# Kernel tuning notes

Hardware: AMD Instinct MI355X
Metric: run time of the kernel (lower is better)

The kernel has to match this reference:

```python
"""Hybrid interleaved backbone for a latent diffusion / flow-matching generator.

Four layers of one trunk. Layer i uses token mixer (i mod 3):
  0: bidirectional gated linear attention (GLA, chunked, low-rank data-dependent decay)
  1: windowed grouped-query attention (+-128 tokens) with a learned per-head sink logit,
     2-D axial rotary on latent tokens
  2: chunked gMLP spatial gating (128-position chunks, one 128x128 mixing matrix per channel group)
Every layer is followed by a dense SwiGLU channel mixer. All sub-layers use sandwich RMSNorm and
adaLN modulation (shift / scale / gate from SiLU(c) for latent tokens, from SiLU(c_ctx) for context).
Context tokens form an un-noised prefix processed by the same weights; they read only context,
latent tokens read context + latent.

Inputs: x (BATCH, SEQ, D_MODEL), c (BATCH, D_MODEL), ctx (BATCH, CTX_LEN, D_MODEL), c_ctx (D_MODEL,),
plus per-layer parameters. Output: latent stream (BATCH, SEQ, D_MODEL).
"""
import jax, jax.numpy as jnp
from jax import lax

D_MODEL = 2048
BATCH = 4
SEQ = 2048
DEPTH = 4

GRID_W = 64
CTX_LEN = 256
N_MIXERS = 3
EPS = 1e-6
NEG_INF = -1e30

D_FF = ((8 * D_MODEL // 3 + 255) // 256) * 256

GLA_HEADS = 4
GLA_DK = D_MODEL // 2
GLA_DV = D_MODEL
GLA_DK_HEAD = GLA_DK // GLA_HEADS
GLA_DV_HEAD = GLA_DV // GLA_HEADS
GLA_RANK = 16
GLA_TAU = 16.0
GLA_CHUNK = 64
GLA_IN = 2 * GLA_DK + 2 * GLA_DV + 2 * GLA_RANK

SWA_HEAD_DIM = 64
SWA_HEADS = D_MODEL // SWA_HEAD_DIM
SWA_KV_HEADS = 4
SWA_GROUP = SWA_HEADS // SWA_KV_HEADS
SWA_WINDOW = 128
SWA_BLOCK = 128
SWA_IN = (SWA_HEADS + 2 * SWA_KV_HEADS) * SWA_HEAD_DIM
ROPE_BASE = 10000.0

GMLP_WIDTH = D_MODEL
GMLP_CHUNK = 128
GMLP_GROUPS = 16
GMLP_GROUP_DIM = GMLP_WIDTH // GMLP_GROUPS

N_A = (DEPTH + 2) // 3
N_B = (DEPTH + 1) // 3
N_C = DEPTH // 3


F32 = jnp.float32


def rmsnorm(x, g):
    xf = x.astype(F32)
    y = xf * lax.rsqrt(jnp.mean(xf * xf, axis=-1, keepdims=True) + EPS)
    return (y * g.astype(F32)).astype(x.dtype)


def layernorm(x, g, b):
    xf = x.astype(F32)
    mu = jnp.mean(xf, axis=-1, keepdims=True)
    var = jnp.mean(jnp.square(xf - mu), axis=-1, keepdims=True)
    return ((xf - mu) * lax.rsqrt(var + EPS) * g.astype(F32) + b.astype(F32)).astype(x.dtype)


def swiglu(h, w1, w3, w2):
    return (jax.nn.silu(h @ w1) * (h @ w3)) @ w2


def axial_rope_tables(n_tokens):
    rows = n_tokens // GRID_W
    quarter = SWA_HEAD_DIM // 4
    inv_freq = ROPE_BASE ** (-jnp.arange(quarter, dtype=F32) / quarter)
    row = jnp.repeat(jnp.arange(rows), GRID_W).astype(F32)
    col = jnp.tile(jnp.arange(GRID_W), rows).astype(F32)
    ang_r = row[:, None] * inv_freq
    ang_c = col[:, None] * inv_freq
    ang = jnp.concatenate([ang_r, ang_r, ang_c, ang_c], axis=-1)
    return jnp.cos(ang), jnp.sin(ang)


def apply_axial_rope(x, cos, sin):
    half, quarter = SWA_HEAD_DIM // 2, SWA_HEAD_DIM // 4

    def rot_half(a):
        return jnp.concatenate([-a[..., quarter:], a[..., :quarter]], axis=-1)

    rot = jnp.concatenate([rot_half(x[..., :half]), rot_half(x[..., half:])], axis=-1)
    return (x * cos + rot * sin).astype(x.dtype)


def gla_chunk_scan(q, k, v, g, s0):
    B, H, T, DK = q.shape
    n = T // GLA_CHUNK

    def split(a):
        return a.reshape(B, H, n, GLA_CHUNK, a.shape[-1]).transpose(2, 0, 1, 3, 4)

    mask = jnp.tril(jnp.ones((GLA_CHUNK, GLA_CHUNK), bool))[:, :, None]

    def step(s, inp):
        qc, kc, vc, gc = inp
        b = jnp.cumsum(gc.astype(F32), axis=2)
        o_inter = jnp.einsum('bhik,bhkv->bhiv', qc * jnp.exp(b), s)
        diff = b[:, :, :, None, :] - b[:, :, None, :, :]
        decay = jnp.where(mask, jnp.exp(jnp.where(mask, diff, 0.0)), 0.0)
        att = jnp.einsum('bhik,bhjk,bhijk->bhij', qc, kc, decay)
        o_intra = jnp.einsum('bhij,bhjv->bhiv', att, vc)
        b_last = b[:, :, -1:, :]
        s_new = (jnp.exp(b_last[:, :, 0, :])[..., None] * s
                 + jnp.einsum('bhjk,bhjv->bhkv', kc * jnp.exp(b_last - b), vc))
        return s_new, o_inter + o_intra

    s_fin, o = lax.scan(step, s0, (split(q), split(k), split(v), split(g)))
    return o.transpose(1, 2, 0, 3, 4).reshape(B, H, T, v.shape[-1]), s_fin


def gla_mixer(hx, hc, w_in, wa2, ba, onorm_g, wo, need_ctx):
    B, L, _ = hx.shape
    Lc = hc.shape[1]
    h = jnp.concatenate([hc, hx], axis=1)
    T = Lc + L
    p = h @ w_in
    q, k, v, og, a_f, a_b = jnp.split(
        p, [GLA_DK, 2 * GLA_DK, 2 * GLA_DK + GLA_DV, 2 * GLA_DK + 2 * GLA_DV,
            2 * GLA_DK + 2 * GLA_DV + GLA_RANK], axis=-1)

    def heads(a):
        return a.reshape(B, T, GLA_HEADS, -1).transpose(0, 2, 1, 3)

    q = heads(q) * (GLA_DK_HEAD ** -0.5)
    k, v = heads(k), heads(v)

    def log_decay(a, d):
        return heads(jax.nn.log_sigmoid((a @ wa2[d] + ba[d]).astype(F32)) / GLA_TAU)

    g_f, g_b = log_decay(a_f, 0), log_decay(a_b, 1)
    s0 = jnp.zeros((B, GLA_HEADS, GLA_DK_HEAD, GLA_DV_HEAD), F32)
    o_f, _ = gla_chunk_scan(q, k, v, g_f, s0)

    def rev(a):
        return jnp.concatenate([jnp.flip(a[:, :, :Lc], 2), jnp.flip(a[:, :, Lc:], 2)], axis=2)

    o_b, _ = gla_chunk_scan(rev(q), rev(k), rev(v), rev(g_b), s0)
    o = o_f + rev(o_b)
    o = rmsnorm(o, onorm_g.reshape(GLA_HEADS, 1, GLA_DV_HEAD))
    o = o.transpose(0, 2, 1, 3).reshape(B, T, GLA_DV).astype(hx.dtype) * jax.nn.silu(og)
    yx = o[:, Lc:] @ wo
    yc = (o[:, :Lc] @ wo) if need_ctx else None
    return yx, yc


def sink_softmax(logits, sink):
    s = jnp.broadcast_to(sink.astype(F32).reshape(SWA_KV_HEADS, SWA_GROUP, 1, 1),
                         logits.shape[:-1] + (1,))
    return jax.nn.softmax(jnp.concatenate([s, logits], axis=-1), axis=-1)[..., 1:]


def swa_mixer(hx, hc, w_in, sink, wo, cos, sin, need_ctx):
    B, L, _ = hx.shape
    Lc = hc.shape[1]
    scale = SWA_HEAD_DIM ** -0.5
    nq, nk = SWA_HEADS * SWA_HEAD_DIM, SWA_KV_HEADS * SWA_HEAD_DIM

    def proj(h):
        p = h @ w_in
        n = h.shape[1]
        q = p[..., :nq].reshape(B, n, SWA_KV_HEADS, SWA_GROUP, SWA_HEAD_DIM)
        k = p[..., nq:nq + nk].reshape(B, n, SWA_KV_HEADS, SWA_HEAD_DIM)
        v = p[..., nq + nk:].reshape(B, n, SWA_KV_HEADS, SWA_HEAD_DIM)
        return q, k, v

    qc, kc, vc = proj(hc)
    qx, kx, vx = proj(hx)
    qx = apply_axial_rope(qx, cos[:, None, None, :], sin[:, None, None, :]) * scale
    kx = apply_axial_rope(kx, cos[:, None, :], sin[:, None, :])
    qc = qc * scale

    pad = ((0, 0), (SWA_WINDOW, SWA_WINDOW), (0, 0), (0, 0))
    kx_p, vx_p = jnp.pad(kx, pad), jnp.pad(vx, pad)
    span = SWA_BLOCK + 2 * SWA_WINDOW

    def block(j):
        start = j * SWA_BLOCK
        qb = lax.dynamic_slice_in_dim(qx, start, SWA_BLOCK, axis=1)
        kb = lax.dynamic_slice_in_dim(kx_p, start, span, axis=1)
        vb = lax.dynamic_slice_in_dim(vx_p, start, span, axis=1)
        qpos = start + jnp.arange(SWA_BLOCK)
        kpos = start - SWA_WINDOW + jnp.arange(span)
        valid = ((jnp.abs(qpos[:, None] - kpos[None, :]) <= SWA_WINDOW)
                 & (kpos[None, :] >= 0) & (kpos[None, :] < L))
        lw = jnp.where(valid, jnp.einsum('bqkgd,bskd->bkgqs', qb, kb).astype(F32), NEG_INF)
        lc = jnp.einsum('bqkgd,bskd->bkgqs', qb, kc).astype(F32)
        p = sink_softmax(jnp.concatenate([lc, lw], axis=-1), sink).astype(vb.dtype)
        return (jnp.einsum('bkgqs,bskd->bqkgd', p[..., :Lc], vc)
                + jnp.einsum('bkgqs,bskd->bqkgd', p[..., Lc:], vb))

    o = lax.map(block, jnp.arange(L // SWA_BLOCK))
    o = jnp.moveaxis(o, 0, 1).reshape(B, L, nq)
    yx = o @ wo
    yc = None
    if need_ctx:
        pc = sink_softmax(jnp.einsum('bqkgd,bskd->bkgqs', qc, kc).astype(F32), sink).astype(vc.dtype)
        oc = jnp.einsum('bkgqs,bskd->bqkgd', pc, vc).reshape(B, Lc, nq)
        yc = oc @ wo
    return yx, yc


def gmlp_mixer(h, w_in, ln_g, ln_b, ws, bs, wo):
    B, T, _ = h.shape
    p = jax.nn.gelu(h @ w_in)
    u, v = p[..., :GMLP_WIDTH], p[..., GMLP_WIDTH:]
    v = layernorm(v, ln_g, ln_b)
    vg = v.reshape(B, T // GMLP_CHUNK, GMLP_CHUNK, GMLP_GROUPS, GMLP_GROUP_DIM)
    mixed = jnp.einsum('gij,bnjgc->bnigc', ws, vg) + bs.T[None, None, :, :, None]
    return (u * mixed.reshape(B, T, GMLP_WIDTH)) @ wo


def setup_inputs(seed: int = 0) -> dict:
    key = jax.random.key(seed)
    ks = jax.random.split(key, 26)
    D, F = D_MODEL, D_FF
    nrm = jax.random.normal
    return {
        "x": nrm(ks[0], (BATCH, SEQ, D), F32),
        "c": nrm(ks[1], (BATCH, D), F32),
        "ctx": nrm(ks[2], (BATCH, CTX_LEN, D), F32),
        "c_ctx": nrm(ks[3], (D,), F32),
        "ada_w": nrm(ks[4], (DEPTH, D, 6 * D), F32) * (0.5 * D ** -0.5),
        "ada_b": nrm(ks[5], (DEPTH, 6 * D), F32) * 0.02,
        "norm_g": 1.0 + 0.05 * nrm(ks[6], (DEPTH, 4, D), F32),
        "ffn_w1": nrm(ks[7], (DEPTH, D, F), F32) * D ** -0.5,
        "ffn_w3": nrm(ks[8], (DEPTH, D, F), F32) * D ** -0.5,
        "ffn_w2": nrm(ks[9], (DEPTH, F, D), F32) * F ** -0.5,
        "gla_w_in": nrm(ks[10], (N_A, D, GLA_IN), F32) * D ** -0.5,
        "gla_wa2": nrm(ks[11], (N_A, 2, GLA_RANK, GLA_DK), F32) * GLA_RANK ** -0.5,
        "gla_ba": nrm(ks[12], (N_A, 2, GLA_DK), F32) * 0.1,
        "gla_onorm_g": 1.0 + 0.05 * nrm(ks[13], (N_A, GLA_DV), F32),
        "gla_wo": nrm(ks[14], (N_A, GLA_DV, D), F32) * GLA_DV ** -0.5,
        "attn_w_in": nrm(ks[15], (N_B, D, SWA_IN), F32) * D ** -0.5,
        "attn_sink": nrm(ks[16], (N_B, SWA_HEADS), F32) * 0.5,
        "attn_wo": nrm(ks[17], (N_B, SWA_HEADS * SWA_HEAD_DIM, D), F32) * (SWA_HEADS * SWA_HEAD_DIM) ** -0.5,
        "gmlp_w_in": nrm(ks[18], (N_C, D, 2 * GMLP_WIDTH), F32) * D ** -0.5,
        "gmlp_ln_g": 1.0 + 0.05 * nrm(ks[19], (N_C, GMLP_WIDTH), F32),
        "gmlp_ln_b": 0.02 * nrm(ks[20], (N_C, GMLP_WIDTH), F32),
        "gmlp_ws": nrm(ks[21], (N_C, GMLP_GROUPS, GMLP_CHUNK, GMLP_CHUNK), F32) * GMLP_CHUNK ** -0.5,
        "gmlp_bs": 1.0 + 0.1 * nrm(ks[22], (N_C, GMLP_GROUPS, GMLP_CHUNK), F32),
        "gmlp_wo": nrm(ks[23], (N_C, GMLP_WIDTH, D), F32) * GMLP_WIDTH ** -0.5,
    }


def reference(x, c, ctx, c_ctx, ada_w, ada_b, norm_g, ffn_w1, ffn_w3, ffn_w2,
              gla_w_in, gla_wa2, gla_ba, gla_onorm_g, gla_wo,
              attn_w_in, attn_sink, attn_wo,
              gmlp_w_in, gmlp_ln_g, gmlp_ln_b, gmlp_ws, gmlp_bs, gmlp_wo):
    L = x.shape[1]
    cos, sin = axial_rope_tables(L)
    cx = ctx
    for i in range(DEPTH):
        last = i == DEPTH - 1
        kind, slot = i % N_MIXERS, i // N_MIXERS
        mod_x = (jax.nn.silu(c) @ ada_w[i] + ada_b[i])[:, None, :]
        mod_c = (jax.nn.silu(c_ctx) @ ada_w[i] + ada_b[i])[None, None, :]
        shm, scm, gm, shf, scf, gf = jnp.split(mod_x, 6, axis=-1)
        shm_c, scm_c, gm_c, shf_c, scf_c, gf_c = jnp.split(mod_c, 6, axis=-1)

        hx = rmsnorm(x, norm_g[i, 0]) * (1.0 + scm) + shm
        hc = rmsnorm(cx, norm_g[i, 0]) * (1.0 + scm_c) + shm_c
        if kind == 0:
            yx, yc = gla_mixer(hx, hc, gla_w_in[slot], gla_wa2[slot], gla_ba[slot],
                               gla_onorm_g[slot], gla_wo[slot], not last)
        elif kind == 1:
            yx, yc = swa_mixer(hx, hc, attn_w_in[slot], attn_sink[slot], attn_wo[slot],
                               cos, sin, not last)
        else:
            gp = (gmlp_w_in[slot], gmlp_ln_g[slot], gmlp_ln_b[slot], gmlp_ws[slot],
                  gmlp_bs[slot], gmlp_wo[slot])
            yx = gmlp_mixer(hx, *gp)
            yc = None if last else gmlp_mixer(hc, *gp)
        x = x + gm * rmsnorm(yx, norm_g[i, 1])
        if not last:
            cx = cx + gm_c * rmsnorm(yc, norm_g[i, 1])

        hx = rmsnorm(x, norm_g[i, 2]) * (1.0 + scf) + shf
        x = x + gf * rmsnorm(swiglu(hx, ffn_w1[i], ffn_w3[i], ffn_w2[i]), norm_g[i, 3])
        if not last:
            hc = rmsnorm(cx, norm_g[i, 2]) * (1.0 + scf_c) + shf_c
            cx = cx + gf_c * rmsnorm(swiglu(hc, ffn_w1[i], ffn_w3[i], ffn_w2[i]), norm_g[i, 3])
    return x
```

## Files before the change

### kernel.hip

```cpp
#define MK_ONE_LAUNCH 1
#include <hip/hip_runtime.h>
#include <cstdio>
#include <cstdint>

#define LAS __attribute__((address_space(3)))
#define GAS __attribute__((address_space(1)))

namespace pg8 {
#define PG8_LAS __attribute__((address_space(3)))
typedef unsigned short bf16_t;
typedef short bf16x8 __attribute__((ext_vector_type(8)));
typedef float f32x4 __attribute__((ext_vector_type(4)));
typedef float f32x2 __attribute__((ext_vector_type(2)));
typedef unsigned u32x4 __attribute__((ext_vector_type(4)));
typedef unsigned u32x2 __attribute__((ext_vector_type(2)));
constexpr int BM = 256, BK = 64, HALF = 128, HTB = HALF * BK * 2  , STAGE_BYTES = 8 * HTB, NXCD = 8, WGM = 4;

__host__ __device__ __forceinline__ int lds_byte(int r, int c) { const int st = (r >> 4) * 2 + (c >> 5), rr = r & 15, cc = c & 31, ob = rr * 64 + cc * 2; return st * 1024 + (ob ^ (((ob >> 9) & 1) << 5)); }
__host__ __device__ __forceinline__ void stage_rc(int b, int& R, int& C) { const int st = b / 1024, sb = b % 1024, swz = sb ^ (((sb >> 9) & 1) << 5); R = (st >> 1) * 16 + swz / 64; C = (st & 1) * 32 + (swz % 64) / 2; }
__host__ __device__ __forceinline__ int perm32(int rho) { const int n = rho >> 4, i = rho & 15; return 8 * (i >> 2) + 4 * n + (i & 3); }

struct Unit { int pm, pn, k0, nt, part, tile; };
struct Gemm { const bf16_t* A; const bf16_t* Bt; int M, N, K, ldk; };

struct Sched {
    int nM, nN, nwg, G, c, skip;
    __device__ __forceinline__ void init(int nM_, int nN_, int G_, int c_, int skip_) { nM = nM_; nN = nN_; nwg = nM * nN; G = G_; c = c_; skip = skip_; one = 0; opm = 0; opn = 0; tail = 0; R = 0; Ssh = 0; Lt = 0; ktn = 0; }
    int one, opm, opn;
    int tail, R, Ssh, Lt, ktn;
    __device__ __forceinline__ void set_tail(int nt_total) { R = nwg / G; Lt = nwg - R * G; tail = 0; Ssh = 0; ktn = 0;
        if (Lt > 0) { const int q = G / Lt; Ssh = q >= 4 ? 2 : (q >= 2 ? 1 : 0); if (Ssh > 0 && ((nt_total >> Ssh) & 1) == 0 && ((nt_total >> Ssh) << Ssh) == nt_total) { tail = 1; ktn = nt_total >> Ssh; } } }
    __device__ __forceinline__ void init_one(bool valid, int pm_, int pn_) { nM = nN = nwg = G = c = skip = 0; tail = 0; R = 0; Ssh = 0; Lt = 0; ktn = 0; one = valid ? 1 : -1; opm = pm_; opn = pn_; }
    __device__ __forceinline__ bool next(int i, Unit& u) const {
        u.k0 = 0; u.nt = 0; u.part = -1; u.tile = 0;
        if (one) { if (one < 0 || i > 0) return false; u.pm = opm; u.pn = opn; return true; }
        long L = (long)i * G + c;
        if (tail && i >= R) { if (i > R || c >= (Lt << Ssh)) return false; u.tile = c >> Ssh; u.part = c & ((1 << Ssh) - 1); u.nt = ktn; u.k0 = u.part * ktn * BK; L = (long)R * G + u.tile; }
        if (L >= nwg) return false;
        int wgid = (int)L; { const int q = nwg / NXCD, r = nwg % NXCD, xcd = wgid % NXCD, off = wgid / NXCD; wgid = (xcd < r ? xcd * (q + 1) : r * (q + 1) + (xcd - r) * q) + off; }
        const int nig = WGM * nN, gid = wgid / nig, fm = gid * WGM, gsz = (nM - fm) < WGM ? (nM - fm) : WGM;
        int pm = fm + ((wgid % nig) % gsz); u.pn = (wgid % nig) / gsz;
        if (skip) pm = pm + (pm >> 3) + 1;
        u.pm = pm; return true;
    }
    __device__ __forceinline__ void a_ready(const Unit&) const {}
    __device__ __forceinline__ void done(const Unit&) const {}
};

typedef __bf16 bf16x2_t __attribute__((ext_vector_type(2)));
__device__ __forceinline__ unsigned cvt_pk_bf16(float lo, float hi) { const f32x2 v = {lo, hi}; const bf16x2_t b = __builtin_convertvector(v, bf16x2_t); return __builtin_bit_cast(unsigned, b); }
__device__ __forceinline__ float silu_f(float x) { return x * __builtin_amdgcn_rcpf(1.0f + __builtin_amdgcn_exp2f(-1.44269504f * x)); }
__device__ __forceinline__ float gelu_tanh_f(float x) { const float z = 0.7978845608f * (x + 0.044715f * x * x * x); return x * __builtin_amdgcn_rcpf(1.0f + __builtin_amdgcn_exp2f(-2.88539008f * z)); }
__device__ __forceinline__ u32x4 pack8(const f32x4& a, const f32x4& b) { u32x4 w; w.x = cvt_pk_bf16(a[0], a[1]); w.y = cvt_pk_bf16(a[2], a[3]); w.z = cvt_pk_bf16(b[0], b[1]); w.w = cvt_pk_bf16(b[2], b[3]); return w; }
__device__ __forceinline__ u32x2 pack4(const f32x4& a) { u32x2 w; w.x = cvt_pk_bf16(a[0], a[1]); w.y = cvt_pk_bf16(a[2], a[3]); return w; }

struct EpiF32 {
    static constexpr bool PERM = false, AFTER_DRAIN = false, SPLITK = false;
    float* C; int ldc;
    __device__ __forceinline__ void operator()(const f32x4 (&acc)[2][2][4][2], const Unit& u, int wr, int wc, int fr, int fq) const {
        const int row0 = u.pm * BM + wr * 64 + fr, col0 = u.pn * BM + wc * 32 + 4 * fq;
#pragma unroll
        for (int ai = 0; ai < 2; ++ai)
#pragma unroll
            for (int m = 0; m < 4; ++m) { float* rowp = C + (size_t)(row0 + ai * HALF + m * 16) * ldc + col0;
#pragma unroll
                for (int bj = 0; bj < 2; ++bj)
#pragma unroll
                    for (int n = 0; n < 2; ++n) *(f32x4*)(rowp + bj * HALF + n * 16) = acc[ai][bj][m][n]; }
    }
};
struct EpiY {
    static constexpr bool PERM = true, AFTER_DRAIN = false, SPLITK = false;
    bf16_t* Y; float* P; int ldc;
    __device__ __forceinline__ void operator()(const f32x4 (&acc)[2][2][4][2], const Unit& u, int wr, int wc, int fr, int fq) const {
        const int row0 = u.pm * BM + wr * 64 + fr, col0 = u.pn * BM + wc * 32 + 8 * fq;
        if (P) {
#pragma unroll
            for (int ai = 0; ai < 2; ++ai)
#pragma unroll
                for (int m = 0; m < 4; ++m) { float* rowp = P + (ptrdiff_t)(row0 + ai * HALF + m * 16) * ldc + col0;
#pragma unroll
                    for (int bj = 0; bj < 2; ++bj) { *(f32x4*)(rowp + bj * HALF) = acc[ai][bj][m][0]; *(f32x4*)(rowp + bj * HALF + 4) = acc[ai][bj][m][1]; } }
        } else {
#pragma unroll
            for (int ai = 0; ai < 2; ++ai)
#pragma unroll
                for (int m = 0; m < 4; ++m) { bf16_t* rowp = Y + (size_t)(row0 + ai * HALF + m * 16) * ldc + col0;
#pragma unroll
                    for (int bj = 0; bj < 2; ++bj) *(u32x4*)(rowp + bj * HALF) = pack8(acc[ai][bj][m][0], acc[ai][bj][m][1]); }
        }
    }
};
struct EpiUp {
    static constexpr bool PERM = true, AFTER_DRAIN = false, SPLITK = true;
    bf16_t* H; int ldc;
    unsigned* cnt; unsigned char* P; PG8_LAS unsigned* flag; int S;
    __device__ __forceinline__ bool combine(f32x4 (&acc)[2][2][4][2], const Unit& u, int tid) const {
        const __amdgpu_buffer_rsrc_t rs = __builtin_amdgcn_make_buffer_rsrc(P, 0, 32 << 20, 0x00020000);
        const unsigned tile0 = (unsigned)(u.tile * S) * (16u * 8192u), lane_off = (unsigned)tid * 16u;
        { const unsigned off = tile0 + (unsigned)u.part * (16u * 8192u) + lane_off;
#pragma unroll
          for (int ai = 0; ai < 2; ++ai)
#pragma unroll
              for (int bj = 0; bj < 2; ++bj)
#pragma unroll
                  for (int m = 0; m < 4; ++m) __builtin_amdgcn_raw_buffer_store_b128(pack8(acc[ai][bj][m][0], acc[ai][bj][m][1]), rs, (int)(off + (unsigned)((ai * 2 + bj) * 4 + m) * 8192u), 0, 16); }
        asm volatile("s_waitcnt vmcnt(0)" ::: "memory");
        __builtin_amdgcn_s_barrier();
        if (tid == 0) {
            const unsigned old = __hip_atomic_fetch_add(cnt + u.tile, 1u, __ATOMIC_RELAXED, __HIP_MEMORY_SCOPE_AGENT);
            const unsigned lastw = (old == (unsigned)(S - 1)) ? 1u : 0u;
            if (lastw) { __builtin_amdgcn_fence(__ATOMIC_ACQUIRE, "agent"); asm volatile("s_waitcnt vmcnt(0)" ::: "memory"); }
            *(volatile PG8_LAS unsigned*)flag = lastw;
            asm volatile("s_waitcnt lgkmcnt(0)" ::: "memory");
        }
        __builtin_amdgcn_s_barrier();
        asm volatile("" ::: "memory");
        const unsigned lastw = *(volatile PG8_LAS unsigned*)flag;
        if (!__builtin_amdgcn_readfirstlane(lastw)) return false;
#pragma unroll
        for (int ai = 0; ai < 2; ++ai)
#pragma unroll
            for (int bj = 0; bj < 2; ++bj)
#pragma unroll
                for (int m = 0; m < 4; ++m) { acc[ai][bj][m][0] = (f32x4){0.f, 0.f, 0.f, 0.f}; acc[ai][bj][m][1] = (f32x4){0.f, 0.f, 0.f, 0.f}; }
        const unsigned char* pb = P + tile0 + lane_off;
#pragma unroll 1
        for (int sl = 0; sl < S; ++sl) {
#pragma unroll
            for (int ai = 0; ai < 2; ++ai) {
                u32x4 w[8];
#pragma unroll
                for (int q = 0; q < 8; ++q) w[q] = *(const GAS u32x4*)(pb + (size_t)(ai * 8 + q) * 8192);
#pragma unroll
                for (int q = 0; q < 8; ++q) { const int bj = q >> 2, m = q & 3;
                    acc[ai][bj][m][0] += (f32x4){__builtin_bit_cast(float, w[q].x << 16), __builtin_bit_cast(float, w[q].x & 0xffff0000u), __builtin_bit_cast(float, w[q].y << 16), __builtin_bit_cast(float, w[q].y & 0xffff0000u)};
                    acc[ai][bj][m][1] += (f32x4){__builtin_bit_cast(float, w[q].z << 16), __builtin_bit_cast(float, w[q].z & 0xffff0000u), __builtin_bit_cast(float, w[q].w << 16), __builtin_bit_cast(float, w[q].w & 0xffff0000u)}; }
            }
            pb += 16 * 8192;
        }
        return true;
    }
    __device__ __forceinline__ void operator()(const f32x4 (&acc)[2][2][4][2], const Unit& u, int wr, int wc, int fr, int fq) const {
        const int row0 = u.pm * BM + wr * 64 + fr, col0 = u.pn * HALF + wc * 32 + 8 * fq;
#pragma unroll
        for (int ai = 0; ai < 2; ++ai)
#pragma unroll
            for (int m = 0; m < 4; ++m) { bf16_t* rowp = H + (size_t)(row0 + ai * HALF + m * 16) * ldc + col0;
                f32x4 v0, v1;
#pragma unroll
                for (int j = 0; j < 4; ++j) { v0[j] = silu_f(acc[ai][0][m][0][j]) * acc[ai][1][m][0][j]; v1[j] = silu_f(acc[ai][0][m][1][j]) * acc[ai][1][m][1][j]; }
                *(u32x4*)rowp = pack8(v0, v1); }
    }
};
struct EpiGlaIn {
    static constexpr bool PERM = true, AFTER_DRAIN = false, SPLITK = false;
    bf16_t *Q, *K, *V, *OG; float* A32;
    __device__ __forceinline__ void operator()(const f32x4 (&acc)[2][2][4][2], const Unit& u, int wr, int wc, int fr, int fq) const {
        const int row0 = u.pm * BM + wr * 64 + fr, pn = u.pn;
        if (pn == 24) {
            if (wc == 0) {
#pragma unroll
                for (int ai = 0; ai < 2; ++ai)
#pragma unroll
                    for (int m = 0; m < 4; ++m) { float* ap = A32 + (size_t)(row0 + ai * HALF + m * 16) * 32 + 8 * fq; *(f32x4*)ap = acc[ai][0][m][0]; *(f32x4*)(ap + 4) = acc[ai][0][m][1]; }
            }
            return;
        }
        bf16_t* base; int ldc, colt; float sc = 1.0f; bool act = false;
        if (pn < 4) { base = Q; ldc = 1024; colt = pn * BM; sc = 0.0625f; }
        else if (pn < 8) { base = K; ldc = 1024; colt = (pn - 4) * BM; }
        else if (pn < 16) { base = V; ldc = 2048; colt = (pn - 8) * BM; }
        else { base = OG; ldc = 2048; colt = (pn - 16) * BM; act = true; }
        const int col0 = colt + wc * 32 + 8 * fq;
#pragma unroll
        for (int ai = 0; ai < 2; ++ai)
#pragma unroll
            for (int m = 0; m < 4; ++m) { bf16_t* rowp = base + (size_t)(row0 + ai * HALF + m * 16) * ldc + col0;
#pragma unroll
                for (int bj = 0; bj < 2; ++bj) { f32x4 v0 = acc[ai][bj][m][0] * sc, v1 = acc[ai][bj][m][1] * sc;
                    if (act) {
#pragma unroll
                        for (int j = 0; j < 4; ++j) { v0[j] = silu_f(v0[j]); v1[j] = silu_f(v1[j]); } }
                    *(u32x4*)(rowp + bj * HALF) = pack8(v0, v1); } }
    }
};
struct EpiSwaIn {
    static constexpr bool PERM = false, AFTER_DRAIN = false, SPLITK = false;
    bf16_t *SQ, *SK, *SV; const float* ropeC; const float* ropeS;
    __device__ __forceinline__ void operator()(const f32x4 (&acc)[2][2][4][2], const Unit& u, int wr, int wc, int fr, int fq) const {
        const int row0 = u.pm * BM + wr * 64 + fr, pn = u.pn;
        bf16_t* base; int ldc, colt; float sc = 1.0f; const bool rope = true;
        if (pn < 8) { base = SQ; ldc = 2048; colt = pn * BM; sc = 0.125f * 1.4426950408889634f; }
        else if (pn == 8) { base = SK; ldc = 256; colt = 0; }
        else {
#pragma unroll
            for (int ai = 0; ai < 2; ++ai)
#pragma unroll
                for (int m = 0; m < 4; ++m) { const int row = row0 + ai * HALF + m * 16, b = row / 2304, t = row - b * 2304;
#pragma unroll
                    for (int bj = 0; bj < 2; ++bj)
#pragma unroll
                        for (int n = 0; n < 2; ++n) { const int c0 = bj * HALF + wc * 32 + n * 16 + 4 * fq; const u32x2 w = pack4(acc[ai][bj][m][n]);
                            bf16_t* vp = SV + ((size_t)(b * 4 + (c0 >> 6)) * 64 + (c0 & 63)) * 2304 + t;
                            vp[0] = (bf16_t)(w.x & 0xffffu); vp[2304] = (bf16_t)(w.x >> 16); vp[2 * 2304] = (bf16_t)(w.y & 0xffffu); vp[3 * 2304] = (bf16_t)(w.y >> 16); } }
            return;
        }
        const int col0 = colt + wc * 32 + 4 * fq, half = wc & 1;
#pragma unroll
        for (int ai = 0; ai < 2; ++ai)
#pragma unroll
            for (int m = 0; m < 4; ++m) { const int row = row0 + ai * HALF + m * 16, t = row % 2304; bf16_t* rowp = base + (size_t)row * ldc + col0;
                f32x4 cs = (f32x4){1.f, 1.f, 1.f, 1.f}, sn = (f32x4){0.f, 0.f, 0.f, 0.f};
                if (rope && t >= 256) { const int tl = t - 256, pos = half ? (tl & 63) : (tl >> 6); cs = *(const f32x4*)(ropeC + pos * 16 + 4 * fq); sn = *(const f32x4*)(ropeS + pos * 16 + 4 * fq); }
#pragma unroll
                for (int bj = 0; bj < 2; ++bj) { const f32x4 x0 = acc[ai][bj][m][0], x1 = acc[ai][bj][m][1];
                    const f32x4 o0 = (x0 * cs - x1 * sn) * sc, o1 = (x1 * cs + x0 * sn) * sc;
                    *(u32x2*)(rowp + bj * HALF) = pack4(o0); *(u32x2*)(rowp + bj * HALF + 16) = pack4(o1); } }
    }
};
struct EpiGmlpIn {
    static constexpr bool PERM = true, AFTER_DRAIN = false, SPLITK = false;
    bf16_t *U, *V;
    __device__ __forceinline__ void operator()(const f32x4 (&acc)[2][2][4][2], const Unit& u, int wr, int wc, int fr, int fq) const {
        const int row0 = u.pm * BM + wr * 64 + fr, pn = u.pn;
        bf16_t* base = pn < 8 ? U : V; const int col0 = (pn & 7) * BM + wc * 32 + 8 * fq;
#pragma unroll
        for (int ai = 0; ai < 2; ++ai)
#pragma unroll
            for (int m = 0; m < 4; ++m) { bf16_t* rowp = base + (size_t)(row0 + ai * HALF + m * 16) * 2048 + col0;
#pragma unroll
                for (int bj = 0; bj < 2; ++bj) { f32x4 v0, v1;
#pragma unroll
                    for (int j = 0; j < 4; ++j) { v0[j] = gelu_tanh_f(acc[ai][bj][m][0][j]); v1[j] = gelu_tanh_f(acc[ai][bj][m][1][j]); }
                    *(u32x4*)(rowp + bj * HALF) = pack8(v0, v1); } }
    }
};

template <class Epi, class Sched, bool ALIGN_EPI = false, bool SP2 = false>
__device__ __forceinline__ void gemm_phase(PG8_LAS unsigned char* lds, const Gemm g, const Sched& S, const Epi& E) {
    int tid_l = threadIdx.x; asm volatile("" : "+v"(tid_l));
    const int tid = tid_l, wid = __builtin_amdgcn_readfirstlane(tid >> 6), lane = tid & 63, wr = wid >> 2, wc = wid & 3, fr = lane & 15, fq = lane >> 4;
    const int K = g.K, nt = K / BK, LDK = g.ldk;
    unsigned voffA[2], voffB[2];
#pragma unroll
    for (int i = 0; i < 2; ++i) { int R, C; stage_rc(tid * 16 + i * 8192, R, C); const int Rb = Epi::PERM ? ((R & ~31) + perm32(R & 31)) : R;
        voffA[i] = (unsigned)(R * LDK + C) * 2u; voffB[i] = (unsigned)(Rb * LDK + C) * 2u; }
    const size_t kstep = (size_t)(BK * 2);
    const size_t hstep = (size_t)HALF * LDK * 2;
    const size_t tstep = 2 * hstep;
    const unsigned ldsw = (unsigned)wid * 1024u;
    const int aoff = lds_byte(wr * 64 + fr, fq * 8), boff = lds_byte(wc * 32 + fr, fq * 8);
#define PG8_SA(b, h) (((b) * 2 + (h)) * HTB)
#define PG8_SB(b, h) ((4 + (b) * 2 + (h)) * HTB)
#define PG8_STAGE(bufoff, gbase, voff) do { _Pragma("unroll") for (int _i = 0; _i < 2; ++_i) \
        __builtin_amdgcn_global_load_lds((const unsigned*)((const char*)(gbase) + (voff)[_i]), (PG8_LAS unsigned*)(lds + (bufoff) + ldsw + _i * 8192), 16, 0, 0); } while (0)
#define PG8_LDA(dst, b, h) do { _Pragma("unroll") for (int m = 0; m < 4; ++m) _Pragma("unroll") for (int k = 0; k < 2; ++k) dst[m][k] = *(const PG8_LAS bf16x8*)(lds + PG8_SA(b, h) + aoff + m * 2048 + k * 1024); } while (0)
#define PG8_LDB(dst, b, h) do { _Pragma("unroll") for (int n = 0; n < 2; ++n) _Pragma("unroll") for (int k = 0; k < 2; ++k) dst[n][k] = *(const PG8_LAS bf16x8*)(lds + PG8_SB(b, h) + boff + n * 2048 + k * 1024); } while (0)
#define PG8_MMA(ai, bj, At, Bt) do { __builtin_amdgcn_s_setprio(1); _Pragma("unroll") for (int m = 0; m < 4; ++m) _Pragma("unroll") for (int n = 0; n < 2; ++n) _Pragma("unroll") for (int k = 0; k < 2; ++k) \
        acc[ai][bj][m][n] = __builtin_amdgcn_mfma_f32_16x16x32_bf16(Bt[n][k], At[m][k], acc[ai][bj][m][n], 0, 0, 0); __builtin_amdgcn_s_setprio(0); } while (0)
#define PG8_WAIT_V(n) asm volatile("s_waitcnt vmcnt(" #n ")" ::: "memory")
#define PG8_WAIT_L(n) asm volatile("s_waitcnt lgkmcnt(" #n ")" ::: "memory")
#define PG8_BAR __builtin_amdgcn_s_barrier()
#define PG8_SCHED __builtin_amdgcn_sched_barrier(0)
    Unit cur, nxt; int ui = 0;
    if (!S.next(0, cur)) return;
    f32x4 acc[2][2][4][2];
#pragma unroll
    for (int a = 0; a < 2; ++a)
#pragma unroll
        for (int b = 0; b < 2; ++b)
#pragma unroll
            for (int m = 0; m < 4; ++m)
#pragma unroll
                for (int n = 0; n < 2; ++n) acc[a][b][m][n] = (f32x4){0.f, 0.f, 0.f, 0.f};
    bf16x8 At[4][2], B0[2][2], B1[2][2];
    const char* cA = (const char*)g.A + (size_t)cur.pm * tstep + (size_t)cur.k0 * 2; const char* cB = (const char*)g.Bt + (size_t)cur.pn * tstep + (size_t)cur.k0 * 2;
    S.a_ready(cur);
    if constexpr (SP2) {
        PG8_STAGE(PG8_SB(0, 0), cB, voffB); PG8_STAGE(PG8_SB(0, 1), cB + hstep, voffB); PG8_STAGE(PG8_SA(0, 0), cA, voffA); PG8_STAGE(PG8_SA(0, 1), cA + hstep, voffA);
        if (wr == 1) PG8_BAR;
        PG8_WAIT_V(2); PG8_BAR;
        PG8_STAGE(PG8_SB(1, 0), cB + kstep, voffB); PG8_STAGE(PG8_SA(1, 0), cA + kstep, voffA); PG8_STAGE(PG8_SB(1, 1), cB + hstep + kstep, voffB);
        PG8_WAIT_V(6); PG8_BAR;
    } else {
        PG8_STAGE(PG8_SB(0, 0), cB, voffB); PG8_STAGE(PG8_SA(0, 0), cA, voffA); PG8_STAGE(PG8_SB(0, 1), cB + hstep, voffB); PG8_STAGE(PG8_SA(0, 1), cA + hstep, voffA);
        if (wr == 1) PG8_BAR;
        PG8_WAIT_V(4); PG8_BAR;
        PG8_STAGE(PG8_SB(1, 0), cB + kstep, voffB); PG8_STAGE(PG8_SA(1, 0), cA + kstep, voffA); PG8_STAGE(PG8_SB(1, 1), cB + hstep + kstep, voffB);
        PG8_WAIT_V(6); PG8_BAR;
    }
    for (;;) {
        const bool has_next = S.next(ui + 1, nxt);
        const char* nA = has_next ? (const char*)g.A + (size_t)nxt.pm * tstep + (size_t)nxt.k0 * 2 : cA; const char* nB = has_next ? (const char*)g.Bt + (size_t)nxt.pn * tstep + (size_t)nxt.k0 * 2 : cB;
        const int unt = cur.nt ? cur.nt : nt;
        for (int t = 0; t < unt; t += 2) {
            const bool last = (t == unt - 2);
            const char* a1 = cA + (size_t)(t + 1) * kstep;
            const char* a2 = last ? nA : cA + (size_t)(t + 2) * kstep; const char* b2 = last ? nB : cB + (size_t)(t + 2) * kstep;
            const char* a3 = a2 + kstep; const char* b3 = b2 + kstep;
            if (last && has_next) S.a_ready(nxt);
            if constexpr (SP2) {
            PG8_LDB(B0, 0, 0); PG8_LDB(B1, 0, 1); PG8_SCHED; PG8_LDA(At, 0, 0); PG8_STAGE(PG8_SA(1, 1), a1 + hstep, voffA);
            PG8_WAIT_V(8); PG8_WAIT_L(0); PG8_BAR; PG8_MMA(0, 0, At, B0); PG8_MMA(0, 1, At, B1); PG8_BAR; PG8_SCHED;
            PG8_LDA(At, 0, 1); PG8_STAGE(PG8_SB(0, 0), b2, voffB); PG8_STAGE(PG8_SB(0, 1), b2 + hstep, voffB); PG8_STAGE(PG8_SA(0, 0), a2, voffA);
            PG8_WAIT_V(8); PG8_WAIT_L(0); PG8_BAR; PG8_MMA(1, 0, At, B0); PG8_MMA(1, 1, At, B1); PG8_BAR; PG8_SCHED;
            PG8_LDB(B0, 1, 0); PG8_LDB(B1, 1, 1); PG8_SCHED; PG8_LDA(At, 1, 0); PG8_STAGE(PG8_SA(0, 1), a2 + hstep, voffA);
            PG8_WAIT_V(8); PG8_WAIT_L(0); PG8_BAR; PG8_MMA(0, 0, At, B0); PG8_MMA(0, 1, At, B1); PG8_BAR; PG8_SCHED;
            PG8_LDA(At, 1, 1); PG8_STAGE(PG8_SB(1, 0), b3, voffB); PG8_STAGE(PG8_SB(1, 1), b3 + hstep, voffB); PG8_STAGE(PG8_SA(1, 0), a3, voffA);
            PG8_WAIT_V(8); PG8_WAIT_L(0); PG8_BAR; PG8_MMA(1, 0, At, B0); PG8_MMA(1, 1, At, B1); PG8_BAR; PG8_SCHED;
            } else {
            PG8_LDB(B0, 0, 0); PG8_SCHED; PG8_LDA(At, 0, 0); PG8_STAGE(PG8_SA(1, 1), a1 + hstep, voffA);
            PG8_WAIT_L(8); PG8_BAR; PG8_WAIT_L(0); PG8_MMA(0, 0, At, B0); PG8_BAR; PG8_SCHED;
            PG8_LDB(B1, 0, 1); PG8_STAGE(PG8_SB(0, 0), b2, voffB);
            PG8_BAR; PG8_WAIT_L(0); PG8_MMA(0, 1, At, B1); PG8_BAR;
            PG8_LDA(At, 0, 1); PG8_STAGE(PG8_SA(0, 0), a2, voffA);
            PG8_BAR; PG8_WAIT_L(0); PG8_MMA(1, 0, At, B0); PG8_BAR; PG8_SCHED;
            PG8_STAGE(PG8_SB(0, 1), b2 + hstep, voffB);
            PG8_WAIT_V(6); PG8_BAR; PG8_MMA(1, 1, At, B1); PG8_BAR;
            PG8_LDB(B0, 1, 0); PG8_SCHED; PG8_LDA(At, 1, 0); PG8_STAGE(PG8_SA(0, 1), a2 + hstep, voffA);
            PG8_WAIT_L(8); PG8_BAR; PG8_WAIT_L(0); PG8_MMA(0, 0, At, B0); PG8_BAR; PG8_SCHED;
            PG8_LDB(B1, 1, 1); PG8_STAGE(PG8_SB(1, 0), b3, voffB);
            PG8_BAR; PG8_WAIT_L(0); PG8_MMA(0, 1, At, B1); PG8_BAR;
            PG8_LDA(At, 1, 1); PG8_STAGE(PG8_SA(1, 0), a3, voffA);
            PG8_BAR; PG8_WAIT_L(0); PG8_MMA(1, 0, At, B0); PG8_BAR; PG8_SCHED;
            PG8_STAGE(PG8_SB(1, 1), b3 + hstep, voffB);
            PG8_WAIT_V(6); PG8_BAR; PG8_MMA(1, 1, At, B1); PG8_BAR;
            }
        }
        if constexpr (ALIGN_EPI) { if (wr == 0) PG8_BAR; }
        bool do_epi = true;
        if constexpr (Epi::SPLITK) { if (cur.part >= 0) do_epi = E.combine(acc, cur, tid); }
        if constexpr (!Epi::AFTER_DRAIN) { if (do_epi) E(acc, cur, wr, wc, fr, fq); S.done(cur); }
        if (!has_next) break;
#pragma unroll
        for (int a = 0; a < 2; ++a)
#pragma unroll
            for (int b = 0; b < 2; ++b)
#pragma unroll
                for (int m = 0; m < 4; ++m)
#pragma unroll
                    for (int n = 0; n < 2; ++n) acc[a][b][m][n] = (f32x4){0.f, 0.f, 0.f, 0.f};
        cur = nxt; cA = nA; cB = nB; ++ui;
        if constexpr (ALIGN_EPI) { if (wr == 1) PG8_BAR; }
    }
    PG8_WAIT_V(0);
    if constexpr (!ALIGN_EPI) { if (wr == 0) PG8_BAR; }
    PG8_BAR;
    if constexpr (Epi::AFTER_DRAIN) { E.fused(acc, cur, wr, wc, fr, fq, lds, wid, lane); S.done(cur); }
#undef PG8_SA
#undef PG8_SB
#undef PG8_STAGE
#undef PG8_LDA
#undef PG8_LDB
#undef PG8_MMA
#undef PG8_WAIT_V
#undef PG8_WAIT_L
#undef PG8_BAR
#undef PG8_SCHED
}
}

typedef unsigned short bf16;
typedef float f32x4 __attribute__((ext_vector_type(4)));
typedef float f32x2 __attribute__((ext_vector_type(2)));
typedef unsigned u32x4 __attribute__((ext_vector_type(4)));
typedef unsigned u32x2 __attribute__((ext_vector_type(2)));
typedef GAS unsigned gu32;
#define RLX_AGENT __ATOMIC_RELAXED, __HIP_MEMORY_SCOPE_AGENT

constexpr int D = 2048, NB = 4, SEQ = 2048, LC = 256, TT = SEQ + LC, M = NB * TT, FF = 5632, DEPTH = 4;
constexpr int NWAVES = 8, NTHREADS = 512;
constexpr float EPS = 1e-6f;
constexpr int GLA_N = 6176, GLA_NP = 6400, SWA_N = 2560, GM_N = 4096;
static_assert(M == 9216 && M % 256 == 0, "row panels");

constexpr size_t MiB = 1u << 20;
constexpr size_t WS_CTL = 0, CTL_ZERO_BYTES = 1 * MiB;
constexpr size_t WS_MOD = 1 * MiB;
constexpr size_t WS_ROPE = 2 * MiB;
constexpr size_t WS_STAT = 3 * MiB;
constexpr size_t WS_A32 = 4 * MiB;
constexpr size_t WS_W = 8 * MiB;
constexpr size_t WS_FFNW = WS_W, FFNW_STRIDE = 66 * MiB, FFNW_W2 = 44 * MiB;
constexpr size_t WS_GLAW = WS_W + 264 * MiB, GLAW_STRIDE = 33 * MiB, GLAW_WO = 25 * MiB;
constexpr size_t WS_SWAW = WS_GLAW + 66 * MiB, SWAW_WO = 10 * MiB;
constexpr size_t WS_GMW = WS_SWAW + 18 * MiB, GMW_WO = 16 * MiB;
constexpr size_t WS_X = 384 * MiB;
constexpr size_t WS_Y = 456 * MiB;
constexpr size_t WS_HA = 528 * MiB;
constexpr size_t WS_HFF = 564 * MiB;
constexpr size_t WS_MIX = 664 * MiB;
constexpr size_t MIX_GQ = 0, MIX_GK = 18 * MiB, MIX_GV = 36 * MiB, MIX_GOG = 72 * MiB, MIX_GOF = 108 * MiB, MIX_GOB = 144 * MiB;
constexpr size_t MIX_GQT = 180 * MiB, MIX_GKT = 216 * MiB, MIX_GVT = 252 * MiB, MIX_GATT = 288 * MiB, MIX_GDEC = 298 * MiB;
constexpr size_t MIX_SQ = 0, MIX_SK = 36 * MiB, MIX_SV = 41 * MiB;
constexpr size_t MIX_U = 0, MIX_V = 36 * MiB;
constexpr size_t WS_YP = 968 * MiB;
constexpr size_t WS_END = 1000 * MiB;
static_assert(WS_GMW + 24 * MiB <= WS_X && WS_HFF + (size_t)M * FF * 2 <= WS_MIX, "d_ws map");
constexpr int CW_SPLIT = 16384;
constexpr int CW_BAR = 4096;

constexpr int RING_BYTES = 131072, LDS_BYTES = 163840, LDSCTL_OFF = LDS_BYTES - 1024, MISC_OFF = LDSCTL_OFF + 320;

#define LDS_WAIT() asm volatile("s_waitcnt lgkmcnt(0)" ::: "memory")
#define VM_WAIT() asm volatile("s_waitcnt vmcnt(0)" ::: "memory")
__device__ __forceinline__ unsigned pk2(float lo, float hi) { return pg8::cvt_pk_bf16(lo, hi); }
__device__ __forceinline__ unsigned f2bf(float f) { return pg8::cvt_pk_bf16(f, 0.f) & 0xffffu; }
__device__ __forceinline__ float bf2f(unsigned short b) { return __builtin_bit_cast(float, (unsigned)b << 16); }
__device__ __forceinline__ float bflo(unsigned u) { return __builtin_bit_cast(float, u << 16); }
__device__ __forceinline__ float bfhi(unsigned u) { return __builtin_bit_cast(float, u & 0xffff0000u); }
__device__ __forceinline__ float wave_sum(float v) {
#pragma unroll
    for (int o = 1; o < 64; o <<= 1) v += __shfl_xor(v, o);
    return v;
}
__device__ __forceinline__ float wave_max(float v) {
#pragma unroll
    for (int o = 1; o < 64; o <<= 1) v = fmaxf(v, __shfl_xor(v, o));
    return v;
}

#define XB_TMO      128
#define XB_XCNT(j)  (256  + 64 * (j))
#define XB_XSUB(j)  (1280 + 64 * (j))
#define XB_XGEN(j)  (2304 + 64 * (j))
#define XB_TOP      3328
#define XB_TOPGEN   3392
#define XCD_BAR_WORDS 3456
#define XB_SPIN_CAP (1u << 18)

__device__ __forceinline__ unsigned xb_ld(unsigned* p)              { return __hip_atomic_load(p, __ATOMIC_RELAXED, __HIP_MEMORY_SCOPE_AGENT); }
__device__ __forceinline__ unsigned xb_add(unsigned* p, unsigned v) { return __hip_atomic_fetch_add(p, v, __ATOMIC_RELAXED, __HIP_MEMORY_SCOPE_AGENT); }
__device__ __forceinline__ unsigned xb_xcc_id() { return (unsigned)__builtin_amdgcn_s_getreg((3 << 11) | 20) & 0xFu; }
#define XB_SPIN(cond, bar) do { unsigned _sp = 0; while (cond) { __builtin_amdgcn_s_sleep(1); \
    if ((++_sp & 255u) == 0u) { if (xb_ld(&(bar)[XB_TMO])) break; if (_sp > XB_SPIN_CAP) { atomicAdd(&(bar)[XB_TMO], 1u); break; } } } } while (0)

struct XcdBarrier {
    unsigned* bar; unsigned x;
    volatile LAS unsigned* st;
};

__device__ __forceinline__ XcdBarrier xcd_barrier_post(unsigned* bar, volatile LAS unsigned* st) {
    XcdBarrier b; b.bar = bar; b.x = xb_xcc_id(); b.st = st;
    if (threadIdx.x == 0) (void)xb_add(&bar[XB_XCNT(b.x)], 1u);
    return b;
}
__device__ __forceinline__ void xcd_barrier_complete(unsigned* bar, unsigned x, unsigned& nloc, unsigned& nx) {
    const unsigned G = gridDim.x * gridDim.y * gridDim.z;
    unsigned sum, cnt, mine, sp = 0u;
    for (;;) {
        sum = 0u; cnt = 0u; mine = 0u;
#pragma unroll
        for (unsigned j = 0; j < 16; ++j) { const unsigned c = xb_ld(&bar[XB_XCNT(j)]); sum += c; cnt += (c > 0u) ? 1u : 0u; mine = (j == x) ? c : mine; }
        if (sum == G) break;
        __builtin_amdgcn_s_sleep(1);
        if ((++sp & 255u) == 0u) { if (xb_ld(&bar[XB_TMO])) break; if (sp > XB_SPIN_CAP) { atomicAdd(&bar[XB_TMO], 1u); break; } }
    }
    nloc = mine > 0u ? mine : 1u; nx = cnt > 0u ? cnt : 1u;
}

__device__ __forceinline__ void xcd_barrier(const XcdBarrier& b) {
    asm volatile("s_waitcnt vmcnt(0)" ::: "memory");
    __syncthreads();
    if (threadIdx.x == 0) {
        unsigned* bar = b.bar;
        __builtin_amdgcn_s_waitcnt(0);
        unsigned nloc = b.st[0], nx = b.st[1];
        if (nloc == 0u) { xcd_barrier_complete(bar, b.x, nloc, nx); b.st[0] = nloc; b.st[1] = nx; }
        const unsigned old = xb_add(&bar[XB_XSUB(b.x)], 1u);
        const unsigned gen = old / nloc;
        if (old + 1u == (gen + 1u) * nloc) {
            __builtin_amdgcn_fence(__ATOMIC_RELEASE, "agent");
            asm volatile("s_waitcnt vmcnt(0)" ::: "memory");
            const unsigned og = xb_add(&bar[XB_TOP], 1u);
            const unsigned tg = og / nx;
            if (og + 1u == (tg + 1u) * nx) xb_add(&bar[XB_TOPGEN], 1u);
            else XB_SPIN(xb_ld(&bar[XB_TOPGEN]) == tg, bar);
            __builtin_amdgcn_fence(__ATOMIC_ACQUIRE, "agent");
            xb_add(&bar[XB_XGEN(b.x)], 1u);
            asm volatile("s_waitcnt vmcnt(0)" ::: "memory");
        } else {
            XB_SPIN(xb_ld(&bar[XB_XGEN(b.x)]) == gen, bar);
            __builtin_amdgcn_fence(__ATOMIC_ACQUIRE, "agent");
            asm volatile("s_waitcnt vmcnt(0)" ::: "memory");
        }
    }
    __syncthreads();
}

struct Args { const float* in[24]; float* out; unsigned char* ws; int ph_lo, ph_hi; };

__device__ __forceinline__ unsigned char* OPQ(unsigned char* p) { asm volatile("" : "+s"(p)); return p; }
__device__ __forceinline__ const float* OPQF(const float* p) { asm volatile("" : "+s"(p)); return p; }
__device__ __forceinline__ const float* input_row(const float* x, const float* ctx, int r) {
    const int b = r / TT, t = r - b * TT;
    return t < LC ? ctx + ((size_t)b * LC + t) * D : x + ((size_t)b * SEQ + (t - LC)) * D;
}

__device__ __forceinline__ void p0_transpose_item(const float* W, int K, int N, bf16* WT, int drow0, int k0, int n0, LAS float* scr, int lane) {
    const int n4 = lane & 15, kr = lane >> 4; const bool ok = (n0 + 4 * n4) < N;
    const float* wp = W + (size_t)(k0 + kr) * N + n0 + 4 * n4;
    f32x4 v[16];
#pragma unroll
    for (int i = 0; i < 16; ++i) v[i] = ok ? __builtin_nontemporal_load((const GAS f32x4*)(wp + (size_t)(4 * i) * N)) : (f32x4){0.f, 0.f, 0.f, 0.f};
#pragma unroll
    for (int i = 0; i < 16; ++i)
#pragma unroll
        for (int q = 0; q < 4; ++q) scr[(4 * i + kr) * 65 + 4 * n4 + q] = v[i][q];
    LDS_WAIT(); asm volatile("" ::: "memory");
    const int c = lane & 7;
#pragma unroll
    for (int jj = 0; jj < 8; ++jj) { const int n = (lane >> 3) + 8 * jj; const LAS float* s = scr + (8 * c) * 65 + n;
        u32x4 o; o.x = pk2(s[0 * 65], s[1 * 65]); o.y = pk2(s[2 * 65], s[3 * 65]); o.z = pk2(s[4 * 65], s[5 * 65]); o.w = pk2(s[6 * 65], s[7 * 65]);
        if (n0 + n < N) *(GAS u32x4*)(WT + (size_t)(drow0 + n) * K + k0 + 8 * c) = o; }
    LDS_WAIT(); asm volatile("" ::: "memory");
}
constexpr int I_FF = 2816, I_FFL = 3 * I_FF, I_GIN = 32 * 97, I_SQ = 32 * 32, I_GLA = I_GIN + I_SQ, I_SWA = 32 * 40 + I_SQ, I_GM = 32 * 64 + I_SQ;
constexpr int IT_G0 = 0, IT_F0 = IT_G0 + I_GLA, IT_SW = IT_F0 + I_FFL, IT_F1 = IT_SW + I_SWA, IT_GM = IT_F1 + I_FFL, IT_F2 = IT_GM + I_GM, IT_G1 = IT_F2 + I_FFL, IT_F3 = IT_G1 + I_GLA, N_TR_ITEMS = IT_F3 + I_FFL;
static_assert(I_FF == (D / 64) * (FF / 64) && I_FF == (FF / 64) * (D / 64) && GLA_N == 96 * 64 + 32 && N_TR_ITEMS == 47424, "transpose items");
#ifndef REACH
#define REACH 0
#endif
#ifndef Q_IN
#define Q_IN 12
#endif
#ifndef Q_WO
#define Q_WO 3
#endif
#ifndef Q_DN
#define Q_DN 5
#endif
#ifndef PROLOGUE_UNTIL
#define PROLOGUE_UNTIL IT_F0
#endif
constexpr int CW_STEAL = 64;
__device__ __forceinline__ int tr_need(int p) {
    if (p < 8) return IT_F0;
    if (p < 9) return IT_F0 + 2 * I_FF;   if (p < 11) return IT_SW;
    if (p < 17) return IT_F1;             if (p < 18) return IT_F1 + 2 * I_FF;   if (p < 20) return IT_GM;
    if (p < 26) return IT_F2;             if (p < 27) return IT_F2 + 2 * I_FF;   if (p < 29) return IT_G1;
    if (p < 35) return IT_F3;             if (p < 36) return IT_F3 + 2 * I_FF;   return N_TR_ITEMS;
}
__device__ __forceinline__ void tr_do_item(const Args& a, int it, LAS float* scr, int lane) {
    unsigned char* ws = OPQ(a.ws);
    int r = it; const float* src; bf16* dst; int K = D, N, nblk, dmode = 0, l = 0; int grp;
    if (r < IT_F0) { grp = 0; l = 0; } else if (r < IT_SW) { grp = 1; l = 0; r -= IT_F0; } else if (r < IT_F1) { grp = 2; r -= IT_SW; } else if (r < IT_GM) { grp = 1; l = 1; r -= IT_F1; }
    else if (r < IT_F2) { grp = 3; r -= IT_GM; } else if (r < IT_G1) { grp = 1; l = 2; r -= IT_F2; } else if (r < IT_F3) { grp = 0; l = 1; r -= IT_G1; } else { grp = 1; l = 3; r -= IT_F3; }
    if (grp == 1) { const int which = r / I_FF; r -= which * I_FF;
        if (which < 2) { src = OPQF(a.in[which ? 8 : 7]) + (size_t)l * D * FF; N = FF; nblk = FF / 64; dst = (bf16*)(ws + WS_FFNW + l * FFNW_STRIDE); dmode = 1 + which; }
        else { src = OPQF(a.in[9]) + (size_t)l * FF * D; K = FF; N = D; nblk = D / 64; dst = (bf16*)(ws + WS_FFNW + l * FFNW_STRIDE + FFNW_W2); } }
    else if (grp == 0) {
        if (r < I_GIN) { src = OPQF(a.in[10]) + (size_t)l * D * GLA_N; N = GLA_N; nblk = 97; dst = (bf16*)(ws + WS_GLAW + l * GLAW_STRIDE); }
        else { r -= I_GIN; src = OPQF(a.in[14]) + (size_t)l * D * D; N = D; nblk = 32; dst = (bf16*)(ws + WS_GLAW + l * GLAW_STRIDE + GLAW_WO); } }
    else if (grp == 2) {
        if (r < 32 * 40) { src = OPQF(a.in[15]); N = SWA_N; nblk = 40; dst = (bf16*)(ws + WS_SWAW); }
        else { r -= 32 * 40; src = OPQF(a.in[17]); N = D; nblk = 32; dst = (bf16*)(ws + WS_SWAW + SWAW_WO); } }
    else {
        if (r < 32 * 64) { src = OPQF(a.in[18]); N = GM_N; nblk = 64; dst = (bf16*)(ws + WS_GMW); }
        else { r -= 32 * 64; src = OPQF(a.in[23]); N = D; nblk = 32; dst = (bf16*)(ws + WS_GMW + GMW_WO); } }
    const int kb = r / nblk, nb = r - kb * nblk, k0 = 64 * kb, n0 = 64 * nb;
    const int drow0 = dmode == 0 ? n0 : ((n0 >> 7) * 256 + (dmode - 1) * 128 + (n0 & 127));
    p0_transpose_item(src, K, N, dst, drow0, k0, n0, scr, lane);
}
__device__ __forceinline__ void tr_pull(const Args& a, LAS unsigned char* lds, int wave, int lane, int until, int max_batches) {
    gu32* ctr = (gu32*)(OPQ(a.ws) + WS_CTL) + CW_STEAL;
    LAS float* scr = (LAS float*)(lds + wave * 16640);
    volatile LAS unsigned* bc = (volatile LAS unsigned*)(lds + MISC_OFF);
    if (until > N_TR_ITEMS) until = N_TR_ITEMS;
    for (int k = 0; k < max_batches; ++k) {
        __syncthreads();
        if (threadIdx.x == 0) { unsigned v = 0xffffffffu; if ((int)__hip_atomic_load(ctr, RLX_AGENT) < until) v = __hip_atomic_fetch_add(ctr, 16u, RLX_AGENT); bc[0] = v; }
        __syncthreads();
        const unsigned base = bc[0];
        if (base == 0xffffffffu || (int)base >= N_TR_ITEMS) break;
#pragma unroll 1
        for (int q = 0; q < 2; ++q) { const int it = (int)base + 8 * q + wave; if (it < N_TR_ITEMS) tr_do_item(a, it, scr, lane); }
    }
}
__device__ __forceinline__ void adaln_unit(const Args& a, LAS unsigned char* lds, int tid, int wave, int lane, int l, int cb) {
    LAS float* SL = (LAS float*)lds;
    LAS float* PART = (LAS float*)(lds + 40960);
    const float* cvec = OPQF(a.in[1]); const float* cctx = OPQF(a.in[3]); const float* ada_w = OPQF(a.in[4]); const float* ada_b = OPQF(a.in[5]);
    float* MOD = (float*)(OPQ(a.ws) + WS_MOD);
    __syncthreads();
    for (int e = tid; e < 5 * D; e += NTHREADS) { const int mi = e / D, k = e - mi * D; const float cv = mi < 4 ? cvec[mi * D + k] : cctx[k]; SL[e] = cv / (1.0f + expf(-cv)); }
    __syncthreads();
    {
        const bool on = lane < 48;
        f32x4 acc[5];
#pragma unroll
        for (int mi = 0; mi < 5; ++mi) acc[mi] = (f32x4){0.f, 0.f, 0.f, 0.f};
        const float* wp = ada_w + ((size_t)l * D + 256 * wave) * (6 * D) + 192 * cb + 4 * (on ? lane : 0);
        const LAS float* sl = SL + 256 * wave;
#pragma unroll 2
        for (int k4 = 0; k4 < 256; k4 += 8) {
            f32x4 wv[8];
#pragma unroll
            for (int q = 0; q < 8; ++q) wv[q] = *(const GAS f32x4*)(wp + (size_t)(k4 + q) * (6 * D));
#pragma unroll
            for (int mi = 0; mi < 5; ++mi) { const f32x4 s4 = *(const LAS f32x4*)(sl + mi * D + k4), s5 = *(const LAS f32x4*)(sl + mi * D + k4 + 4);
#pragma unroll
                for (int q = 0; q < 4; ++q) { acc[mi] += wv[q] * s4[q]; acc[mi] += wv[4 + q] * s5[q]; } }
        }
        if (on) {
#pragma unroll
            for (int mi = 0; mi < 5; ++mi) *(LAS f32x4*)(PART + (wave * 5 + mi) * 192 + 4 * lane) = acc[mi]; }
        __syncthreads();
        for (int e = tid; e < 5 * 192; e += NTHREADS) { const int mi = e / 192, cc = e - mi * 192; float s = ada_b[l * 6 * D + 192 * cb + cc];
#pragma unroll
            for (int w = 0; w < 8; ++w) s += PART[(w * 5 + mi) * 192 + cc];
            MOD[(size_t)(l * 5 + mi) * (6 * D) + 192 * cb + cc] = s; }
        __syncthreads();
    }
}
__device__ __forceinline__ void p0_rope(const Args& a, int tid) {
    float* RC = (float*)(OPQ(a.ws) + WS_ROPE); float* RS = RC + 1024;
    for (int e = tid; e < 1024; e += NTHREADS) {
        const int pos = e >> 4, f = e & 15;
        double inv = 1.0; for (int i = 0; i < f; ++i) inv *= 0.56234132519034908;
        const double x = (double)pos * (double)(float)inv;
        const double twopi = 6.283185307179586476925;
        const double n = __builtin_rint(x * (1.0 / twopi)); const double r = x - n * twopi;
        double s = r, c = 1.0, ts = r, tc = 1.0; const double r2 = r * r;
#pragma unroll
        for (int i = 1; i <= 16; ++i) { tc = -tc * r2 * (1.0 / (double)((2 * i - 1) * (2 * i))); c += tc; ts = -ts * r2 * (1.0 / (double)((2 * i) * (2 * i + 1))); s += ts; }
        RC[e] = (float)c; RS[e] = (float)s;
    }
}

__device__ __forceinline__ void load_row8(const float* p, int lane, f32x4 (&v)[8]) {
#pragma unroll
    for (int j = 0; j < 8; ++j) v[j] = *(const GAS f32x4*)(p + (64 * j + lane) * 4);
}
__device__ __forceinline__ float sumsq8(const f32x4 (&v)[8]) { float s = 0.f;
#pragma unroll
    for (int j = 0; j < 8; ++j) s += (v[j].x * v[j].x + v[j].y * v[j].y) + (v[j].z * v[j].z + v[j].w * v[j].w);
    return s; }
__device__ __forceinline__ void store_h8(bf16* hrow, int lane, const f32x4 (&v)[8]) {
#pragma unroll
    for (int j = 0; j < 8; ++j) { u32x2 w; w.x = pk2(v[j].x, v[j].y); w.y = pk2(v[j].z, v[j].w); *(GAS u32x2*)(hrow + (64 * j + lane) * 4) = w; }
}
__device__ __forceinline__ void wave_rows(int rb, int wave, int& r0, int& nr) { nr = wave < 4 ? 5 : 4; r0 = rb * 36 + (wave < 4 ? 5 * wave : 20 + 4 * (wave - 4)); }

__device__ __forceinline__ void norm0_phase(const Args& a, int wave, int lane, int wg, int G) {
    const float* MOD = (const float*)(OPQ(a.ws) + WS_MOD); const float* ng = OPQF(a.in[6]); bf16* HA = (bf16*)(OPQ(a.ws) + WS_HA);
    for (int rb = wg; rb < 256; rb += G) {
        int r0, nr; wave_rows(rb, wave, r0, nr);
        int cur = -1; f32x4 cB[8], cC[8];
        for (int r = r0; r < r0 + nr; ++r) {
            const int b = r / TT, t = r - b * TT, mi = t < LC ? 4 : b;
            if (mi != cur) { cur = mi; const float* mod = MOD + (size_t)mi * (6 * D); f32x4 g[8], sc[8];
                load_row8(ng, lane, g); load_row8(mod + D, lane, sc); load_row8(mod, lane, cC);
#pragma unroll
                for (int j = 0; j < 8; ++j) cB[j] = g[j] * (1.0f + sc[j]); }
            f32x4 x[8]; load_row8(input_row(OPQF(a.in[0]), OPQF(a.in[2]), r), lane, x);
            const float rs = 1.0f / sqrtf(wave_sum(sumsq8(x)) * (1.0f / D) + EPS);
#pragma unroll
            for (int j = 0; j < 8; ++j) x[j] = x[j] * rs * cB[j] + cC[j];
            store_h8(HA + (size_t)r * D, lane, x);
        }
    }
}
__device__ __forceinline__ void load_xrow(const float* fin, const bf16* Xb, bool from_input, int lane, f32x4 (&x)[8]) {
    if (from_input) load_row8(fin, lane, x);
    else {
#pragma unroll
        for (int j = 0; j < 8; ++j) { const u32x2 w = *(const GAS u32x2*)(Xb + (64 * j + lane) * 4); x[j] = (f32x4){bflo(w.x), bfhi(w.x), bflo(w.y), bfhi(w.y)}; } }
}
template <int WHICH> __device__ __forceinline__ void resid_phase(const Args& a, int l, LAS unsigned char* lds, int tid, int wave, int lane, int wg, int G) {
    const float* MOD = (const float*)(OPQ(a.ws) + WS_MOD); const float* ng = OPQF(a.in[6]);
    bf16* X = (bf16*)(OPQ(a.ws) + WS_X); const bf16* Y = (const bf16*)(OPQ(a.ws) + WS_Y); bf16* HA = (bf16*)(OPQ(a.ws) + WS_HA);
    const float* YP = (const float*)(OPQ(a.ws) + WS_YP); const float* xin = OPQF(a.in[0]); const float* cin = OPQF(a.in[2]);
    const bool last = (l == DEPTH - 1), final_out = last && WHICH == 1, from_input = (l == 0 && WHICH == 0);
    LAS float* PAR = (LAS float*)lds;
    for (int rb = wg; rb < 256; rb += G) {
        const int bb = (rb * 36) / TT;
        __syncthreads();
#pragma unroll
        for (int slot = 0; slot < 2; ++slot) { const int mi = slot ? bb : 4; const float* mod = MOD + (size_t)(l * 5 + mi) * (6 * D);
            const f32x4 gt = *(const GAS f32x4*)(mod + (WHICH ? 5 : 2) * D + 4 * tid), gy = *(const GAS f32x4*)(ng + (size_t)(l * 4 + (WHICH ? 3 : 1)) * D + 4 * tid);
            *(LAS f32x4*)(PAR + (slot * 3 + 0) * D + 4 * tid) = gt * gy;
            if (!final_out) { const float* gn = WHICH ? ng + (size_t)((l + 1) * 4) * D : ng + (size_t)(l * 4 + 2) * D;
                const float* modn = WHICH ? MOD + (size_t)((l + 1) * 5 + mi) * (6 * D) : mod;
                const f32x4 g = *(const GAS f32x4*)(gn + 4 * tid), sc = *(const GAS f32x4*)(modn + (WHICH ? 1 : 4) * D + 4 * tid), sh = *(const GAS f32x4*)(modn + (WHICH ? 0 : 3) * D + 4 * tid);
                *(LAS f32x4*)(PAR + (slot * 3 + 1) * D + 4 * tid) = g * (1.0f + sc); *(LAS f32x4*)(PAR + (slot * 3 + 2) * D + 4 * tid) = sh; } }
        __syncthreads();
        int r0, nr; wave_rows(rb, wave, r0, nr);
        f32x4 x[8], xn[8]; u32x2 yb[8], ybn[8];
        { const int r = r0; const int b = r / TT, t = r - b * TT;
          load_xrow(from_input ? input_row(xin, cin, r) : nullptr, X + (size_t)r * D, from_input, lane, x);
          if (t >= LC) {
#pragma unroll
              for (int j = 0; j < 8; ++j) yb[j] = *(const GAS u32x2*)(Y + (size_t)r * D + (64 * j + lane) * 4); } }
#pragma unroll 1
        for (int r = r0; r < r0 + nr; ++r) {
            const int b = r / TT, t = r - b * TT;
            if (r + 1 < r0 + nr) { const int rn = r + 1, bn = rn / TT, tn = rn - bn * TT;
                load_xrow(from_input ? input_row(xin, cin, rn) : nullptr, X + (size_t)rn * D, from_input, lane, xn);
                if (tn >= LC) {
#pragma unroll
                    for (int j = 0; j < 8; ++j) ybn[j] = *(const GAS u32x2*)(Y + (size_t)rn * D + (64 * j + lane) * 4); } }
            if (!(last && t < LC)) {
            const LAS float* par = PAR + (t < LC ? 0 : 3 * D);
            f32x4 y[8];
            if (t < LC) { const float* yp = YP + (size_t)(b * LC + t) * D; load_row8(yp, lane, y);
#pragma unroll
                for (int sl = 1; sl < 4; ++sl) { f32x4 pp[8]; load_row8(yp + (size_t)sl * (NB * LC) * D, lane, pp);
#pragma unroll
                    for (int j = 0; j < 8; ++j) y[j] += pp[j]; } }
            else {
#pragma unroll
                for (int j = 0; j < 8; ++j) y[j] = (f32x4){bflo(yb[j].x), bfhi(yb[j].x), bflo(yb[j].y), bfhi(yb[j].y)}; }
            const float rs = 1.0f / sqrtf(wave_sum(sumsq8(y)) * (1.0f / D) + EPS);
#pragma unroll
            for (int j = 0; j < 8; ++j) x[j] = x[j] + *(const LAS f32x4*)(par + (64 * j + lane) * 4) * (y[j] * rs);
            if (final_out) { float* xd = a.out + ((size_t)b * SEQ + (t - LC)) * D;
#pragma unroll
                for (int j = 0; j < 8; ++j) *(GAS f32x4*)(xd + (64 * j + lane) * 4) = x[j]; }
            else {
                store_h8(X + (size_t)r * D, lane, x);
                const float rs2 = 1.0f / sqrtf(wave_sum(sumsq8(x)) * (1.0f / D) + EPS);
#pragma unroll
                for (int j = 0; j < 8; ++j) x[j] = x[j] * rs2 * *(const LAS f32x4*)(par + D + (64 * j + lane) * 4) + *(const LAS f32x4*)(par + 2 * D + (64 * j + lane) * 4);
                store_h8(HA + (size_t)r * D, lane, x);
            }
            }
#pragma unroll
            for (int j = 0; j < 8; ++j) { x[j] = xn[j]; yb[j] = ybn[j]; }
        }
    }
}

typedef float f32x16 __attribute__((ext_vector_type(16)));
typedef short bf16x8v __attribute__((ext_vector_type(8)));
constexpr int GL_ST = 528;
__device__ __forceinline__ float log_sigmoid_f(float z) { return fminf(z, 0.f) - __logf(1.0f + __expf(-fabsf(z))); }
template <int DIR> __device__ __forceinline__ void gla_prep_unit(const Args& a, int slot, int u, LAS unsigned char* lds, int tid, int wave, int lane) {
    LAS float* As = (LAS float*)lds;
    LAS float* TOT = (LAS float*)(lds + 4096);
    LAS unsigned char* Qs = lds + 8192;
    LAS unsigned char* Ks = lds + 8192 + 64 * GL_ST;
    LAS unsigned char* Vs = lds + 8192 + 128 * GL_ST;
    const bf16* Q = (const bf16*)(OPQ(a.ws) + WS_MIX + MIX_GQ); const bf16* Kb = (const bf16*)(OPQ(a.ws) + WS_MIX + MIX_GK); const bf16* V = (const bf16*)(OPQ(a.ws) + WS_MIX + MIX_GV);
    bf16* QT = (bf16*)(OPQ(a.ws) + WS_MIX + MIX_GQT); bf16* KT = (bf16*)(OPQ(a.ws) + WS_MIX + MIX_GKT); bf16* VT = (bf16*)(OPQ(a.ws) + WS_MIX + MIX_GVT); bf16* ATT = (bf16*)(OPQ(a.ws) + WS_MIX + MIX_GATT); float* DEC = (float*)(OPQ(a.ws) + WS_MIX + MIX_GDEC);
    const float* A32 = (const float*)(OPQ(a.ws) + WS_A32);
    const int c = (u >> 1) % 36, bh = (u >> 1) / 36, h = bh & 3, b = bh >> 2;
    const size_t row0 = (size_t)b * TT + 64 * c;
    const int kk = tid & 255, hf = tid >> 8;
    __syncthreads();
    for (int e = tid; e < 1024; e += NTHREADS) As[e] = A32[(row0 + (e >> 4)) * 32 + 16 * DIR + (e & 15)];
#pragma unroll
    for (int q = 0; q < 4; ++q) { const int e = tid + NTHREADS * q, i = e >> 5, ch = e & 31; *(LAS u32x4*)(Vs + i * GL_ST + 16 * ch) = *(const GAS u32x4*)(V + (row0 + i) * 2048 + h * 512 + 256 * DIR + 8 * ch); }
    unsigned short qraw[32], kraw[32];
    { const bf16* qp = Q + (row0 + 32 * hf) * 1024 + h * 256 + kk; const bf16* kp = Kb + (row0 + 32 * hf) * 1024 + h * 256 + kk;
#pragma unroll
      for (int p = 0; p < 32; ++p) { qraw[p] = qp[(size_t)p * 1024]; kraw[p] = kp[(size_t)p * 1024]; } }
    const float bias = OPQF(a.in[12])[(size_t)(slot * 2 + DIR) * 1024 + h * 256 + kk];
    LAS float* Zs = (LAS float*)(lds + 8192);
    float bq[2][4];
    { const float* wp = OPQF(a.in[11]) + (size_t)(slot * 2 + DIR) * 16 * 1024 + h * 256 + (lane & 15);
#pragma unroll
      for (int t2 = 0; t2 < 2; ++t2)
#pragma unroll
          for (int ks = 0; ks < 4; ++ks) bq[t2][ks] = wp[(size_t)(4 * ks + (lane >> 4)) * 1024 + 16 * (2 * wave + t2)]; }
    __syncthreads();
#pragma unroll
    for (int tm = 0; tm < 4; ++tm) { float aq[4];
#pragma unroll
        for (int ks = 0; ks < 4; ++ks) aq[ks] = As[(16 * tm + (lane & 15)) * 16 + 4 * ks + (lane >> 4)];
#pragma unroll
        for (int t2 = 0; t2 < 2; ++t2) { f32x4 zc = (f32x4){0.f, 0.f, 0.f, 0.f};
#pragma unroll
            for (int ks = 0; ks < 4; ++ks) zc = __builtin_amdgcn_mfma_f32_16x16x4f32(aq[ks], bq[t2][ks], zc, 0, 0, 0);
#pragma unroll
            for (int r = 0; r < 4; ++r) Zs[(16 * tm + 4 * (lane >> 4) + r) * 256 + 16 * (2 * wave + t2) + (lane & 15)] = zc[r]; } }
    __syncthreads();
    float lc[32]; float run = 0.f;
#pragma unroll
    for (int s = 0; s < 32; ++s) { const int p = DIR ? 31 - s : s, i = 32 * hf + p; const float z = bias + Zs[i * 256 + kk];
        run += log_sigmoid_f(z) * 0.0625f; lc[p] = run; }
    TOT[hf * 256 + kk] = run;
    __syncthreads();
    const float tot0 = TOT[kk], tot1 = TOT[256 + kk];
    const float off = DIR ? (hf == 0 ? tot1 : 0.f) : (hf == 1 ? tot0 : 0.f);
    const float dec = expf(tot0 + tot1);
    {
#pragma unroll
      for (int p = 0; p < 32; ++p) { const int i = 32 * hf + p; const float bb = lc[p] + off, eb = __expf(bb), ebi = __expf(-bb);
        const float qv = bf2f(qraw[p]), kv = bf2f(kraw[p]);
        const unsigned short qt = (unsigned short)f2bf(qv * eb); *(LAS unsigned short*)(Qs + i * GL_ST + 2 * kk) = qt;
        const float kh = kv * ebi; *(LAS unsigned short*)(Ks + i * GL_ST + 2 * kk) = (unsigned short)f2bf(kh); lc[p] = kh * dec; } }
#pragma unroll
    for (int g = 0; g < 4; ++g) { u32x4 o;
#pragma unroll
        for (int q = 0; q < 4; ++q) o[q] = pk2(lc[8 * g + 2 * q], lc[8 * g + 2 * q + 1]);
        *(GAS u32x4*)(KT + ((size_t)u * 256 + kk) * 64 + 32 * hf + 8 * g) = o; }
    if (hf == 0) DEC[(size_t)u * 256 + kk] = dec;
    __syncthreads();
#pragma unroll
    for (int q = 0; q < 4; ++q) { const int e = tid + NTHREADS * q, i = e >> 5, ch = e & 31; *(GAS u32x4*)(QT + ((size_t)u * 64 + i) * 256 + 8 * ch) = *(const LAS u32x4*)(Qs + i * GL_ST + 16 * ch); }
    { const int tr = wave >> 1, tc0 = (wave & 1) * 2, l15 = lane & 15, kq = lane >> 4;
      f32x4 acc[2] = {(f32x4){0.f, 0.f, 0.f, 0.f}, (f32x4){0.f, 0.f, 0.f, 0.f}};
#pragma unroll
      for (int s = 0; s < 8; ++s) { const bf16x8v af = *(const LAS bf16x8v*)(Qs + (16 * tr + l15) * GL_ST + (32 * s + 8 * kq) * 2);
#pragma unroll
          for (int t2 = 0; t2 < 2; ++t2) { const bf16x8v bfr = *(const LAS bf16x8v*)(Ks + (16 * (tc0 + t2) + l15) * GL_ST + (32 * s + 8 * kq) * 2);
              acc[t2] = __builtin_amdgcn_mfma_f32_16x16x32_bf16(af, bfr, acc[t2], 0, 0, 0); } }
#pragma unroll
      for (int t2 = 0; t2 < 2; ++t2)
#pragma unroll
          for (int r = 0; r < 4; ++r) { const int i = 16 * tr + 4 * kq + r, j = 16 * (tc0 + t2) + l15; const bool keep = DIR ? (j >= i) : (j <= i);
              ATT[((size_t)u * 64 + i) * 64 + j] = (bf16)f2bf(keep ? acc[t2][r] : 0.f); } }
    { bf16* vt = VT + ((size_t)(u >> 1) * 512 + 256 * DIR + kk) * 64 + 32 * hf;
#pragma unroll
      for (int g = 0; g < 4; ++g) { u32x4 o;
#pragma unroll
          for (int q = 0; q < 4; ++q) { const int i = 32 * hf + 8 * g + 2 * q;
              o[q] = (unsigned)*(const LAS unsigned short*)(Vs + i * GL_ST + 2 * kk) | ((unsigned)*(const LAS unsigned short*)(Vs + (i + 1) * GL_ST + 2 * kk) << 16); }
          *(GAS u32x4*)(vt + 8 * g) = o; } }
}
__device__ __forceinline__ void gla_prep_phase(const Args& a, int slot, LAS unsigned char* lds, int tid, int wave, int lane, int wg, int G) {
    for (int u = wg; u < 1152; u += G) { if (u & 1) gla_prep_unit<1>(a, slot, u, lds, tid, wave, lane); else gla_prep_unit<0>(a, slot, u, lds, tid, wave, lane); }
}
constexpr int GS_VST = 144, GS_STB = 64 * GL_ST, GS_VSB = 64 * GS_VST;
struct ScanB { bf16x8v Qf[8], Af[2]; };
struct ScanC { bf16x8v Kf[2][4]; };
__device__ __forceinline__ int scan_chunk(int dir, int n) { return dir ? (n < 4 ? 3 - n : 39 - n) : n; }
__device__ __forceinline__ void scan_load_b(ScanB& o, const bf16* QT, const bf16* ATT, size_t u, int wave, int l15, int kq) {
#pragma unroll
    for (int s = 0; s < 8; ++s) o.Qf[s] = *(const GAS bf16x8v*)(QT + (u * 64 + 16 * wave + l15) * 256 + 32 * s + 8 * kq);
#pragma unroll
    for (int s = 0; s < 2; ++s) o.Af[s] = *(const GAS bf16x8v*)(ATT + (u * 64 + 16 * wave + l15) * 64 + 32 * s + 8 * kq);
}
__device__ __forceinline__ void scan_load_c(ScanC& o, const bf16* KT, size_t u, int cw, int r32, int hi) {
#pragma unroll
    for (int mt = 0; mt < 2; ++mt)
#pragma unroll
        for (int s = 0; s < 4; ++s) o.Kf[mt][s] = *(const GAS bf16x8v*)(KT + (u * 256 + 64 * cw + 32 * mt + r32) * 64 + 16 * s + 8 * hi);
}
__device__ __forceinline__ void scan_part_o(const ScanB& o, LAS unsigned char* os, const LAS unsigned char* stp, const LAS unsigned char* vs, int wave, int l15, int kq) {
    f32x4 oacc[4];
#pragma unroll
    for (int t4 = 0; t4 < 4; ++t4) oacc[t4] = (f32x4){0.f, 0.f, 0.f, 0.f};
    bf16x8v bfr[2][4];
#pragma unroll
    for (int t4 = 0; t4 < 4; ++t4) bfr[0][t4] = *(const LAS bf16x8v*)(stp + (16 * t4 + l15) * GL_ST + (8 * kq) * 2);
#pragma unroll
    for (int g = 0; g < 10; ++g) {
        if (g + 1 < 10) { const int s = g + 1;
#pragma unroll
            for (int t4 = 0; t4 < 4; ++t4) bfr[(g + 1) & 1][t4] = s < 8 ? *(const LAS bf16x8v*)(stp + (16 * t4 + l15) * GL_ST + (32 * s + 8 * kq) * 2)
                                                                         : *(const LAS bf16x8v*)(vs + (16 * t4 + l15) * GS_VST + (32 * (s - 8) + 8 * kq) * 2); }
#pragma unroll
        for (int t4 = 0; t4 < 4; ++t4) oacc[t4] = __builtin_amdgcn_mfma_f32_16x16x32_bf16(g < 8 ? o.Qf[g] : o.Af[g - 8], bfr[g & 1][t4], oacc[t4], 0, 0, 0);
    }
#pragma unroll
    for (int t4 = 0; t4 < 4; ++t4)
#pragma unroll
        for (int r = 0; r < 4; ++r) *(LAS unsigned short*)(os + (16 * wave + 4 * kq + r) * GS_VST + (16 * t4 + l15) * 2) = (unsigned short)f2bf(oacc[t4][r]);
}
__device__ __forceinline__ void scan_part_s(const ScanC& oc, f32x16 (&S)[2][2], LAS unsigned char* stn, const LAS unsigned char* vs, const LAS float* decs, int cw, int r32, int hi) {
    bf16x8v vfr[4][2];
#pragma unroll
    for (int s = 0; s < 4; ++s)
#pragma unroll
        for (int nt = 0; nt < 2; ++nt) vfr[s][nt] = *(const LAS bf16x8v*)(vs + (32 * nt + r32) * GS_VST + (16 * s + 8 * hi) * 2);
#pragma unroll
    for (int mt = 0; mt < 2; ++mt)
#pragma unroll
        for (int g = 0; g < 4; ++g) { const f32x4 dc = *(const LAS f32x4*)(decs + 64 * cw + 32 * mt + 8 * g + 4 * hi);
#pragma unroll
            for (int nt = 0; nt < 2; ++nt)
#pragma unroll
                for (int q = 0; q < 4; ++q) S[mt][nt][4 * g + q] *= dc[q]; }
#pragma unroll
    for (int s = 0; s < 4; ++s)
#pragma unroll
        for (int mt = 0; mt < 2; ++mt)
#pragma unroll
            for (int nt = 0; nt < 2; ++nt) S[mt][nt] = __builtin_amdgcn_mfma_f32_32x32x16_bf16(oc.Kf[mt][s], vfr[s][nt], S[mt][nt], 0, 0, 0);
#pragma unroll
    for (int mt = 0; mt < 2; ++mt)
#pragma unroll
        for (int nt = 0; nt < 2; ++nt)
#pragma unroll
            for (int g = 0; g < 4; ++g) { u32x2 w2; w2.x = pg8::cvt_pk_bf16(S[mt][nt][4 * g], S[mt][nt][4 * g + 1]); w2.y = pg8::cvt_pk_bf16(S[mt][nt][4 * g + 2], S[mt][nt][4 * g + 3]);
                *(LAS u32x2*)(stn + (32 * nt + r32) * GL_ST + (64 * cw + 32 * mt + 8 * g + 4 * hi) * 2) = w2; }
}
__device__ __forceinline__ void scan_flush_o(const LAS unsigned char* os, bf16* O, int b, int h, int c, int dvs, int tid) {
    const u32x4 v = *(const LAS u32x4*)(os + (tid >> 3) * GS_VST + 16 * (tid & 7));
    bf16* op = O + ((size_t)b * TT + 64 * c + (tid >> 3)) * 2048 + h * 512 + 64 * dvs + 8 * (tid & 7);
    asm volatile("s_waitcnt lgkmcnt(0)\n\tglobal_store_dwordx4 %0, %1, off\n\ts_nop 2" :: "v"(op), "v"(v) : "memory");
}
template <bool OW> __device__ __forceinline__ void gla_scan_body(const Args& a, LAS unsigned char* lds, int tid, int wave, int lane, int wg, int G) {
    const bf16* QT = (const bf16*)(OPQ(a.ws) + WS_MIX + MIX_GQT); const bf16* KT = (const bf16*)(OPQ(a.ws) + WS_MIX + MIX_GKT); const bf16* VT = (const bf16*)(OPQ(a.ws) + WS_MIX + MIX_GVT);
    const bf16* ATT = (const bf16*)(OPQ(a.ws) + WS_MIX + MIX_GATT); const float* DEC = (const float*)(OPQ(a.ws) + WS_MIX + MIX_GDEC);
    LAS unsigned char* ST = lds; LAS unsigned char* Vs = lds + 2 * GS_STB; LAS unsigned char* Os = lds + 2 * GS_STB + 2 * GS_VSB; LAS float* DECs = (LAS float*)(lds + 2 * GS_STB + 4 * GS_VSB);
    const int l15 = lane & 15, kq = lane >> 4, r32 = lane & 31, hi = lane >> 5, cw = wave & 3;
    const int vso = (tid >> 3) * GS_VST + 16 * (tid & 7);
    for (int item = wg; item < 256; item += G) {
        const int dvs = (item >> 3) & 7, combo = (item & 7) * 4 + (item >> 6), dir = combo & 1, h = (combo >> 1) & 3, b = combo >> 3, bh = b * 4 + h;
        bf16* O = (bf16*)(OPQ(a.ws) + WS_MIX + (dir ? MIX_GOB : MIX_GOF));
        __syncthreads();
        for (int e = tid; e < GS_STB / 16; e += NTHREADS) *(LAS u32x4*)(ST + GS_STB + 16 * e) = (u32x4){0u, 0u, 0u, 0u};
        f32x16 S[2][2];
#pragma unroll
        for (int mt = 0; mt < 2; ++mt)
#pragma unroll
            for (int nt = 0; nt < 2; ++nt)
#pragma unroll
                for (int i = 0; i < 16; ++i) S[mt][nt][i] = 0.f;
        ScanB BA, BB; ScanC CA, CB; u32x4 vA, vB; f32x4 dA = (f32x4){0.f, 0.f, 0.f, 0.f}, dB = dA;
#define SCAN_BAR() do { asm volatile("s_waitcnt lgkmcnt(0)" ::: "memory"); __builtin_amdgcn_s_barrier(); asm volatile("" ::: "memory"); } while (0)
#define SCAN_LOAD(BS, CS, vr, dr, n_) do { const int c_ = scan_chunk(dir, (n_)); const size_t uv_ = (size_t)bh * 36 + c_, u_ = uv_ * 2 + dir; \
            vr = *(const GAS u32x4*)(VT + (uv_ * 512 + 64 * dvs + (tid >> 3)) * 64 + 8 * (tid & 7)); if (tid < 64) dr = *(const GAS f32x4*)(DEC + u_ * 256 + 4 * tid); \
            if constexpr (OW) scan_load_b(BS, QT, ATT, u_, wave, l15, kq); else scan_load_c(CS, KT, u_, cw, r32, hi); } while (0)
#define SCAN_STAGE(vr, dr, buf) do { *(LAS u32x4*)(Vs + (buf) * GS_VSB + vso) = vr; if (tid < 64) *(LAS f32x4*)(DECs + (buf) * 256 + 4 * tid) = dr; } while (0)
#define SCAN_STEP(BS, CS, n_) do { const int n__ = (n_); if constexpr (OW) scan_part_o(BS, Os + (n__ & 1) * GS_VSB, ST + ((n__ + 1) & 1) * GS_STB, Vs + (n__ & 1) * GS_VSB, wave, l15, kq); \
            else scan_part_s(CS, S, ST + (n__ & 1) * GS_STB, Vs + (n__ & 1) * GS_VSB, DECs + (n__ & 1) * 256, cw, r32, hi); } while (0)
        SCAN_LOAD(BA, CA, vA, dA, 0);
        SCAN_STAGE(vA, dA, 0);
        SCAN_LOAD(BB, CB, vB, dB, 1);
        SCAN_BAR();
#pragma unroll 1
        for (int n = 0; n < 36; n += 2) {
            SCAN_STEP(BA, CA, n);
            SCAN_STAGE(vB, dB, 1);
            if (n > 0) scan_flush_o(Os + GS_VSB, O, b, h, scan_chunk(dir, n - 1), dvs, tid);
            SCAN_LOAD(BA, CA, vA, dA, n + 2 < 36 ? n + 2 : 35);
            SCAN_BAR();
            SCAN_STEP(BB, CB, n + 1);
            SCAN_STAGE(vA, dA, 0);
            scan_flush_o(Os, O, b, h, scan_chunk(dir, n), dvs, tid);
            SCAN_LOAD(BB, CB, vB, dB, n + 3 < 36 ? n + 3 : 35);
            SCAN_BAR();
        }
        scan_flush_o(Os + GS_VSB, O, b, h, scan_chunk(dir, 35), dvs, tid);
#undef SCAN_BAR
#undef SCAN_LOAD
#undef SCAN_STAGE
#undef SCAN_STEP
    }
}
__device__ __forceinline__ void gla_scan_phase(const Args& a, LAS unsigned char* lds, int tid, int wave, int lane, int wg, int G) {
    if (wave < 4) gla_scan_body<true>(a, lds, tid, wave, lane, wg, G); else gla_scan_body<false>(a, lds, tid, wave, lane, wg, G);
}
__device__ __forceinline__ void gla_onorm_phase(const Args& a, int slot, bool skip_ctx, int lane, int gw, int ngw) {
    const bf16* OF = (const bf16*)(OPQ(a.ws) + WS_MIX + MIX_GOF); const bf16* OB = (const bf16*)(OPQ(a.ws) + WS_MIX + MIX_GOB); const bf16* OG = (const bf16*)(OPQ(a.ws) + WS_MIX + MIX_GOG);
    const float* og_g = OPQF(a.in[13]) + (size_t)slot * D; bf16* HA = (bf16*)(OPQ(a.ws) + WS_HA);
    for (int r = gw; r < M; r += ngw) {
        if (skip_ctx && (r % TT) < LC) continue;
#pragma unroll
        for (int hh = 0; hh < 4; ++hh) {
            const size_t off = (size_t)r * D + hh * 512 + 8 * lane;
            const u32x4 f = *(const GAS u32x4*)(OF + off), bk = *(const GAS u32x4*)(OB + off), g = *(const GAS u32x4*)(OG + off);
            float o[8];
#pragma unroll
            for (int q = 0; q < 4; ++q) { o[2 * q] = bflo(f[q]) + bflo(bk[q]); o[2 * q + 1] = bfhi(f[q]) + bfhi(bk[q]); }
            float ss = 0.f;
#pragma unroll
            for (int q = 0; q < 8; ++q) ss += o[q] * o[q];
            const float rs = 1.0f / sqrtf(wave_sum(ss) * (1.0f / 512.0f) + EPS);
            const f32x4 w0 = *(const GAS f32x4*)(og_g + hh * 512 + 8 * lane), w1 = *(const GAS f32x4*)(og_g + hh * 512 + 8 * lane + 4);
            u32x4 w;
#pragma unroll
            for (int q = 0; q < 4; ++q) { const float wa = q < 2 ? w0[2 * q] : w1[2 * q - 4], wb = q < 2 ? w0[2 * q + 1] : w1[2 * q - 3];
                w[q] = pk2(o[2 * q] * rs * wa * bflo(g[q]), o[2 * q + 1] * rs * wb * bfhi(g[q])); }
            *(GAS u32x4*)(HA + off) = w;
        }
    }
}

constexpr int ATT_KST = 144, ATT_VST = 136, ATT_KB = 64 * ATT_KST, ATT_VB = 64 * ATT_VST;
__device__ __forceinline__ void swa_attn_phase(const Args& a, bool skip_ctx, LAS unsigned char* lds, int tid, int wave, int lane, int wg, int G) {
    const bf16* SQ = (const bf16*)(OPQ(a.ws) + WS_MIX + MIX_SQ); const bf16* SK = (const bf16*)(OPQ(a.ws) + WS_MIX + MIX_SK); const bf16* SVT = (const bf16*)(OPQ(a.ws) + WS_MIX + MIX_SV);
    const float* sink = OPQF(a.in[16]); bf16* HA = (bf16*)(OPQ(a.ws) + WS_HA);
    LAS unsigned char* Kb = lds; LAS unsigned char* Vb = lds + 2 * ATT_KB;
    const int r32 = lane & 31, hi = lane >> 5, srow = tid >> 3, sch = tid & 7;
    const int nunits = skip_ctx ? 512 : 576;
    for (int ui = wg; ui < nunits; ui += G) {
        const bool lat = ui < 512;
        int b, kvh, qb; { const int w = ui & 255, x = w & 7, s = w >> 3;
            if (lat) { const int combo = 2 * x + (ui >> 8); b = combo >> 2; kvh = combo & 3; qb = s; }
            else { const int combo = 2 * x + (s & 1); b = combo >> 2; kvh = combo & 3; qb = (s >> 1) & 3; } }
        const int head = kvh * 8 + wave;
        const int tq0 = lat ? LC + 64 * qb : 64 * qb;
        const int w_lo = qb - 2 < 0 ? 0 : qb - 2, w_hi = qb + 2 > 31 ? 31 : qb + 2;
        const int ntile = lat ? 4 + (w_hi - w_lo + 1) : 4;
        const bf16* kbase = SK + (size_t)b * TT * 256 + kvh * 64 + (size_t)srow * 256 + 8 * sch;
        const bf16* vbase = SVT + ((size_t)(b * 4 + kvh) * 64 + srow) * TT + 8 * sch;
        bf16x8v Qf[2][4];
#pragma unroll
        for (int nt = 0; nt < 2; ++nt)
#pragma unroll
            for (int ks = 0; ks < 4; ++ks) Qf[nt][ks] = *(const GAS bf16x8v*)(SQ + ((size_t)b * TT + tq0 + 32 * nt + r32) * D + head * 64 + 16 * ks + 8 * hi);
        const float sink2 = sink[head] * 1.4426950408889634f;
        float m2[2] = {sink2, sink2}, ls[2] = {hi ? 0.f : 1.f, hi ? 0.f : 1.f};
        f32x16 O[2][2];
#pragma unroll
        for (int dt = 0; dt < 2; ++dt)
#pragma unroll
            for (int nt = 0; nt < 2; ++nt)
#pragma unroll
                for (int i = 0; i < 16; ++i) O[dt][nt][i] = 0.f;
        u32x4 kreg, vreg;
        { const int t0 = 0; kreg = *(const GAS u32x4*)(kbase + (size_t)t0 * 256); vreg = *(const GAS u32x4*)(vbase + t0); }
        *(LAS u32x4*)(Kb + srow * ATT_KST + 16 * sch) = kreg;
        *(LAS u32x2*)(Vb + srow * ATT_VST + 16 * sch) = (u32x2){vreg.x, vreg.y}; *(LAS u32x2*)(Vb + srow * ATT_VST + 16 * sch + 8) = (u32x2){vreg.z, vreg.w};
        __syncthreads();
#pragma unroll 1
        for (int j = 0; j < ntile; ++j) {
            const int buf = j & 1;
            if (j + 1 < ntile) { const int jn = j + 1; const int t0 = jn < 4 ? 64 * jn : LC + 64 * (w_lo + jn - 4);
                kreg = *(const GAS u32x4*)(kbase + (size_t)t0 * 256); vreg = *(const GAS u32x4*)(vbase + t0); }
            const int rel = j < 4 ? 0 : (w_lo + j - 4) - qb;
            const bool masked = (rel == 2 || rel == -2);
            const LAS unsigned char* kt = Kb + buf * ATT_KB; const LAS unsigned char* vt = Vb + buf * ATT_VB;
#pragma unroll
            for (int nt = 0; nt < 2; ++nt) {
                f32x16 s[2];
#pragma unroll
                for (int mt = 0; mt < 2; ++mt) {
#pragma unroll
                    for (int i = 0; i < 16; ++i) s[mt][i] = -m2[nt];
#pragma unroll
                    for (int ks = 0; ks < 4; ++ks) { const bf16x8v kf = *(const LAS bf16x8v*)(kt + (32 * mt + r32) * ATT_KST + (16 * ks + 8 * hi) * 2);
                        s[mt] = __builtin_amdgcn_mfma_f32_32x32x16_bf16(kf, Qf[nt][ks], s[mt], 0, 0, 0); }
                }
                __builtin_amdgcn_sched_barrier(0);
                if (masked) {
                    int mb = r32 - 4 * hi - 64 * rel; asm volatile("" : "+v"(mb));
#pragma unroll
                    for (int mt = 0; mt < 2; ++mt)
#pragma unroll
                        for (int i = 0; i < 16; ++i) { const int cc = 32 * mt + (i & 3) + 8 * (i >> 2) - 32 * nt;
                            if (mb > 128 + cc || mb < cc - 128) s[mt][i] = -1e30f; }
                }
                float mx = s[0][0];
#pragma unroll
                for (int i = 1; i < 16; ++i) mx = fmaxf(mx, s[0][i]);
#pragma unroll
                for (int i = 0; i < 16; ++i) mx = fmaxf(mx, s[1][i]);
                mx = fmaxf(mx, __shfl_xor(mx, 32));
                if (__any(mx > 8.0f)) { const float dlt = fmaxf(mx, 0.f), alpha = __builtin_amdgcn_exp2f(-dlt); m2[nt] += dlt; ls[nt] *= alpha;
#pragma unroll
                    for (int mt = 0; mt < 2; ++mt)
#pragma unroll
                        for (int i = 0; i < 16; ++i) s[mt][i] -= dlt;
#pragma unroll
                    for (int dt = 0; dt < 2; ++dt)
#pragma unroll
                        for (int i = 0; i < 16; ++i) O[dt][nt][i] *= alpha; }
                float psum = 0.f;
#pragma unroll
                for (int mt = 0; mt < 2; ++mt)
#pragma unroll
                    for (int i = 0; i < 16; ++i) { s[mt][i] = __builtin_amdgcn_exp2f(s[mt][i]); psum += s[mt][i]; }
                ls[nt] += psum;
                __builtin_amdgcn_sched_barrier(0);
                bf16x8v Pf[2][2];
#pragma unroll
                for (int mt = 0; mt < 2; ++mt)
#pragma unroll
                    for (int s2 = 0; s2 < 2; ++s2) { u32x4 w;
#pragma unroll
                        for (int q = 0; q < 4; ++q) w[q] = pg8::cvt_pk_bf16(s[mt][8 * s2 + 2 * q], s[mt][8 * s2 + 2 * q + 1]);
                        Pf[mt][s2] = __builtin_bit_cast(bf16x8v, w); }
#pragma unroll
                for (int dt = 0; dt < 2; ++dt)
#pragma unroll
                    for (int mt = 0; mt < 2; ++mt)
#pragma unroll
                        for (int s2 = 0; s2 < 2; ++s2) { const LAS unsigned char* vp = vt + (32 * dt + r32) * ATT_VST + (32 * mt + 16 * s2 + 4 * hi) * 2;
                            const u32x2 lo = *(const LAS u32x2*)vp, hh = *(const LAS u32x2*)(vp + 16);
                            const bf16x8v vf = __builtin_bit_cast(bf16x8v, (u32x4){lo.x, lo.y, hh.x, hh.y});
                            O[dt][nt] = __builtin_amdgcn_mfma_f32_32x32x16_bf16(vf, Pf[mt][s2], O[dt][nt], 0, 0, 0); }
                __builtin_amdgcn_sched_barrier(0);
            }
            if (j + 1 < ntile) { const int nb = buf ^ 1;
                *(LAS u32x4*)(Kb + nb * ATT_KB + srow * ATT_KST + 16 * sch) = kreg;
                *(LAS u32x2*)(Vb + nb * ATT_VB + srow * ATT_VST + 16 * sch) = (u32x2){vreg.x, vreg.y}; *(LAS u32x2*)(Vb + nb * ATT_VB + srow * ATT_VST + 16 * sch + 8) = (u32x2){vreg.z, vreg.w}; }
            __syncthreads();
        }
#pragma unroll
        for (int nt = 0; nt < 2; ++nt) {
            const float lt = ls[nt] + __shfl_xor(ls[nt], 32), inv = 1.0f / lt;
            bf16* op = HA + ((size_t)b * TT + tq0 + 32 * nt + r32) * D + head * 64 + 4 * hi;
#pragma unroll
            for (int dt = 0; dt < 2; ++dt)
#pragma unroll
                for (int g = 0; g < 4; ++g) { u32x2 w; w.x = pg8::cvt_pk_bf16(O[dt][nt][4 * g] * inv, O[dt][nt][4 * g + 1] * inv); w.y = pg8::cvt_pk_bf16(O[dt][nt][4 * g + 2] * inv, O[dt][nt][4 * g + 3] * inv);
                    *(GAS u32x2*)(op + 32 * dt + 8 * g) = w; }
        }
    }
}

__device__ __forceinline__ void gmlp_stats_phase(const Args& a, bool skip_ctx, int lane, int gw, int ngw) {
    const bf16* V = (const bf16*)(OPQ(a.ws) + WS_MIX + MIX_V); float* MU = (float*)(OPQ(a.ws) + WS_STAT); float* RS = MU + M;
    for (int r = gw; r < M; r += ngw) {
        if (skip_ctx && (r % TT) < LC) continue;
        float v[32];
#pragma unroll
        for (int j = 0; j < 4; ++j) { const u32x4 w = *(const GAS u32x4*)(V + (size_t)r * D + 512 * j + 8 * lane);
#pragma unroll
            for (int q = 0; q < 4; ++q) { v[8 * j + 2 * q] = bflo(w[q]); v[8 * j + 2 * q + 1] = bfhi(w[q]); } }
        float s = 0.f;
#pragma unroll
        for (int j = 0; j < 32; ++j) s += v[j];
        const float mean = wave_sum(s) * (1.0f / D); float q2 = 0.f;
#pragma unroll
        for (int j = 0; j < 32; ++j) { const float d = v[j] - mean; q2 += d * d; }
        const float var = wave_sum(q2) * (1.0f / D);
        if (lane == 0) { MU[r] = mean; RS[r] = 1.0f / sqrtf(var + EPS); }
    }
}
constexpr int GM_ST = 272;
__device__ __forceinline__ void gmlp_spatial_phase(const Args& a, bool skip_ctx, LAS unsigned char* lds, int tid, int wave, int lane, int wg, int G) {
    LAS unsigned char* VT = lds;
    LAS unsigned char* WSs = lds + 128 * GM_ST;
    const bf16* U = (const bf16*)(OPQ(a.ws) + WS_MIX + MIX_U); const bf16* V = (const bf16*)(OPQ(a.ws) + WS_MIX + MIX_V);
    const float* MU = (const float*)(OPQ(a.ws) + WS_STAT); const float* RS = MU + M;
    const float* lng = OPQF(a.in[19]); const float* lnb = OPQF(a.in[20]); const float* wsp = OPQF(a.in[21]); const float* bs = OPQF(a.in[22]); bf16* HA = (bf16*)(OPQ(a.ws) + WS_HA);
    const int l15 = lane & 15, kq = lane >> 4;
    for (int g = wg & 15; g < 16; g += (G >= 16 ? 16 : G)) {
        if (G < 16 && false) {}
        const int C0 = 128 * g;
        __syncthreads();
        for (int e = tid; e < 128 * 32; e += NTHREADS) { const int i = e >> 5, j4 = e & 31; const f32x4 w = *(const GAS f32x4*)(wsp + (size_t)g * 16384 + i * 128 + 4 * j4);
            u32x2 o; o.x = pk2(w[0], w[1]); o.y = pk2(w[2], w[3]); *(LAS u32x2*)(WSs + i * GM_ST + 8 * j4) = o; }
        for (int n = wg >> 4; n < 72; n += (G >> 4 > 0 ? G >> 4 : 1)) {
            const int R0 = 128 * n;
            if (skip_ctx && (R0 % TT) < LC) continue;
            __syncthreads();
#pragma unroll
            for (int q = 0; q < 4; ++q) { const int e = tid + NTHREADS * q, j = e >> 4, c8 = (e & 15) * 8;
                const u32x4 vv = *(const GAS u32x4*)(V + (size_t)(R0 + j) * D + C0 + c8); const float mu = MU[R0 + j], rs = RS[R0 + j];
                const f32x4 g0 = *(const GAS f32x4*)(lng + C0 + c8), g1 = *(const GAS f32x4*)(lng + C0 + c8 + 4), b0 = *(const GAS f32x4*)(lnb + C0 + c8), b1 = *(const GAS f32x4*)(lnb + C0 + c8 + 4);
#pragma unroll
                for (int k = 0; k < 4; ++k) { const float x0 = (bflo(vv[k]) - mu) * rs, x1 = (bfhi(vv[k]) - mu) * rs;
                    const float ga = k < 2 ? g0[2 * k] : g1[2 * k - 4], gb = k < 2 ? g0[2 * k + 1] : g1[2 * k - 3], ba_ = k < 2 ? b0[2 * k] : b1[2 * k - 4], bb = k < 2 ? b0[2 * k + 1] : b1[2 * k - 3];
                    const int sw = ((((j >> 3) ^ (c8 >> 3)) & 15) << 4) + (j & 7) * 2;
                    *(LAS unsigned short*)(VT + (c8 + 2 * k) * GM_ST + sw) = (unsigned short)f2bf(x0 * ga + ba_);
                    *(LAS unsigned short*)(VT + (c8 + 2 * k + 1) * GM_ST + sw) = (unsigned short)f2bf(x1 * gb + bb); } }
            __syncthreads();
            bf16x8v Bf[4];
#pragma unroll
            for (int ks = 0; ks < 4; ++ks) Bf[ks] = *(const LAS bf16x8v*)(WSs + (16 * wave + l15) * GM_ST + (32 * ks + 8 * kq) * 2);
            const int i = 16 * wave + l15; const float bsv = bs[g * 128 + i];
            const size_t orow = (size_t)(R0 + i) * D + C0 + 4 * kq;
#pragma unroll
            for (int ct = 0; ct < 8; ++ct) { f32x4 acc = (f32x4){0.f, 0.f, 0.f, 0.f};
#pragma unroll
                for (int ks = 0; ks < 4; ++ks) { const int cr = 16 * ct + l15; const bf16x8v af = *(const LAS bf16x8v*)(VT + cr * GM_ST + ((((4 * ks + kq) ^ (cr >> 3)) & 15) << 4));
                    acc = __builtin_amdgcn_mfma_f32_16x16x32_bf16(af, Bf[ks], acc, 0, 0, 0); }
                const u32x2 uu = *(const GAS u32x2*)(U + orow + 16 * ct);
                u32x2 o; o.x = pk2(bflo(uu.x) * (acc[0] + bsv), bfhi(uu.x) * (acc[1] + bsv)); o.y = pk2(bflo(uu.y) * (acc[2] + bsv), bfhi(uu.y) * (acc[3] + bsv));
                *(GAS u32x2*)(HA + orow + 16 * ct) = o; }
        }
    }
}

#ifndef SITE_MASK
#define SITE_MASK 0x1ff
#endif
#define SITE(n) (((SITE_MASK) >> (n)) & 1)
#ifndef DUP_PHASE
#define DUP_PHASE (-1)
#endif
#define REPS(p) for (int rep_ = 0; rep_ < (((p) == DUP_PHASE) ? 2 : 1); ++rep_)
constexpr int N_PHASES = 2 + 9 * DEPTH;
__host__ __device__ constexpr bool phase_exists(int p) { if (p < 2) return true; const int q = (p - 2) % 9, kind = ((p - 2) / 9) % 3; return !((q == 2 && kind == 1) || (q == 3 && kind != 0)); }

__global__ void __launch_bounds__(NTHREADS, 2) trunk_fwd(Args args) {
    extern __shared__ __attribute__((aligned(16))) unsigned char lds_raw[];
    LAS unsigned char* lds = (LAS unsigned char*)lds_raw;
    const int wave = __builtin_amdgcn_readfirstlane((int)threadIdx.x >> 6);
#define FRESH_WS() unsigned char* ws = args.ws; asm volatile("" : "+s"(ws))
#define FRESH_TID() int tid_f = threadIdx.x; asm volatile("" : "+v"(tid_f)); const int tid = tid_f, lane = tid & 63; (void)lane
    const int G = gridDim.x, wg = blockIdx.x;
    const int gw = wg * NWAVES + wave, ngw = G * NWAVES;
    unsigned char* ws = args.ws;
    gu32* ctl = (gu32*)(OPQ(args.ws) + WS_CTL);
    for (int u = threadIdx.x; u < (LDS_BYTES - LDSCTL_OFF) / 4; u += NTHREADS) ((LAS unsigned*)(lds + LDSCTL_OFF))[u] = 0u;
    __syncthreads();
    XcdBarrier bar = xcd_barrier_post((unsigned*)(ctl + CW_BAR), (volatile LAS unsigned*)(lds + MISC_OFF) + 8);
    const int lo = args.ph_lo, hi = args.ph_hi;
#define IN(k) (lo <= (k) && (k) < hi)
#define PULL(until, quota) do { int tp_ = threadIdx.x; asm volatile("" : "+v"(tp_)); tr_pull(args, lds, wave, tp_ & 63, (until), (quota)); } while (0)
#define LIGHT(nunits) (((nunits) % G) != 0 && wg >= ((nunits) % G))
#define SEAM(k) do { if ((k) + 1 < hi) { XcdBarrier bl = bar; asm volatile("" : "+s"(bl.bar)); xcd_barrier(bl); } } while (0)

    if (IN(0) && SITE(8)) { FRESH_TID(); REPS(0) { if (wg < 64) adaln_unit(args, lds, tid, wave, lane, 0, wg); if (wg == G - 1) p0_rope(args, tid); tr_pull(args, lds, wave, lane, PROLOGUE_UNTIL, 1 << 20); __syncthreads(); } SEAM(0); }
    if (IN(1) && SITE(8)) { FRESH_TID(); norm0_phase(args, wave, lane, wg, G); SEAM(1); }

    const pg8::bf16_t* HA = (const pg8::bf16_t*)(OPQ(args.ws) + WS_HA);
#pragma unroll 1
    for (int l = 0; l < DEPTH; ++l) {
        const int base = 2 + 9 * l, kind = l % 3, slot = l / 3;
        const bool last = (l == DEPTH - 1);
        if (IN(base + 0)) { REPS(base + 0) {
            if (kind == 0) {
                pg8::Gemm g{HA, (const pg8::bf16_t*)(OPQ(args.ws) + WS_GLAW + slot * GLAW_STRIDE), M, GLA_NP, D, D}; pg8::Sched S; S.init(M / 256, GLA_NP / 256, G, wg, 0);
                pg8::EpiGlaIn E{(pg8::bf16_t*)(OPQ(args.ws) + WS_MIX + MIX_GQ), (pg8::bf16_t*)(OPQ(args.ws) + WS_MIX + MIX_GK), (pg8::bf16_t*)(OPQ(args.ws) + WS_MIX + MIX_GV), (pg8::bf16_t*)(OPQ(args.ws) + WS_MIX + MIX_GOG), (float*)(OPQ(args.ws) + WS_A32)};
                if (SITE(0)) pg8::gemm_phase<pg8::EpiGlaIn, pg8::Sched, true, true>(lds, g, S, E);
            } else if (kind == 1) {
                pg8::Gemm g{HA, (const pg8::bf16_t*)(OPQ(args.ws) + WS_SWAW), M, SWA_N, D, D}; pg8::Sched S; S.init(M / 256, SWA_N / 256, G, wg, 0);
                pg8::EpiSwaIn E{(pg8::bf16_t*)(OPQ(args.ws) + WS_MIX + MIX_SQ), (pg8::bf16_t*)(OPQ(args.ws) + WS_MIX + MIX_SK), (pg8::bf16_t*)(OPQ(args.ws) + WS_MIX + MIX_SV), (const float*)(OPQ(args.ws) + WS_ROPE), (const float*)(OPQ(args.ws) + WS_ROPE) + 1024};
                if (SITE(1)) pg8::gemm_phase<pg8::EpiSwaIn, pg8::Sched, true, true>(lds, g, S, E);
            } else {
                pg8::Gemm g{HA, (const pg8::bf16_t*)(OPQ(args.ws) + WS_GMW), M, GM_N, D, D}; pg8::Sched S; S.init(M / 256, GM_N / 256, G, wg, 0);
                pg8::EpiGmlpIn E{(pg8::bf16_t*)(OPQ(args.ws) + WS_MIX + MIX_U), (pg8::bf16_t*)(OPQ(args.ws) + WS_MIX + MIX_V)};
                if (SITE(2)) pg8::gemm_phase<pg8::EpiGmlpIn, pg8::Sched, true, true>(lds, g, S, E);
            }
            { const int nun = 36 * (kind == 0 ? GLA_NP / 256 : (kind == 1 ? SWA_N / 256 : GM_N / 256)); if (LIGHT(nun)) { const int li = wg - (nun % G); if (!last && li < 64) { FRESH_TID(); adaln_unit(args, lds, tid, wave, lane, l + 1, li); } PULL(tr_need(base + 6 + REACH), Q_IN); } }
            } SEAM(base + 0);
        }
        if (IN(base + 1)) { FRESH_TID(); REPS(base + 1) {
            if (kind == 0) gla_prep_phase(args, slot, lds, tid, wave, lane, wg, G);
            else if (kind == 1) swa_attn_phase(args, last, lds, tid, wave, lane, wg, G);
            else gmlp_stats_phase(args, last, lane, gw, ngw);
            __syncthreads(); } SEAM(base + 1);
        }
        if (IN(base + 2) && kind != 1) { FRESH_TID(); REPS(base + 2) {
            if (kind == 0) gla_scan_phase(args, lds, tid, wave, lane, wg, G);
            else gmlp_spatial_phase(args, last, lds, tid, wave, lane, wg, G);
            __syncthreads(); } SEAM(base + 2);
        }
        if (IN(base + 3) && kind == 0) { FRESH_TID(); REPS(base + 3) {
            gla_onorm_phase(args, slot, last, lane, gw, ngw);
            __syncthreads(); } SEAM(base + 3);
        }
        if (IN(base + 4)) { REPS(base + 4) {
            const size_t wo = kind == 0 ? WS_GLAW + slot * GLAW_STRIDE + GLAW_WO : (kind == 1 ? WS_SWAW + SWAW_WO : WS_GMW + GMW_WO);
#pragma unroll 1
            for (int pass = 0; pass < (last ? 1 : 2); ++pass) {
                pg8::Gemm g{HA, (const pg8::bf16_t*)(OPQ(args.ws) + wo), M, D, D, D}; pg8::Sched S; S.init(32, D / 256, G, wg, 1);
                pg8::EpiY E{(pg8::bf16_t*)(OPQ(args.ws) + WS_Y), nullptr, D};
                if (pass) { const int cp = wg >> 5, sl = wg & 3, Ks = D / 4; g.A += sl * Ks; g.Bt += sl * Ks; g.K = Ks; S.init_one(wg < 128, 9 * cp, (wg >> 2) & 7);
                    E.P = (float*)(OPQ(args.ws) + WS_YP) + (ptrdiff_t)sl * (NB * LC) * D + (ptrdiff_t)(cp - 9 * cp) * 256 * D; }
                if (SITE(3)) pg8::gemm_phase<pg8::EpiY, pg8::Sched, true, true>(lds, g, S, E);
            }
            if (!last && wg >= 128) PULL(tr_need(base + 6 + REACH), Q_WO);
            } SEAM(base + 4);
        }
        if (IN(base + 5)) { FRESH_TID(); if (SITE(7)) resid_phase<0>(args, l, lds, tid, wave, lane, wg, G); PULL(tr_need(base + 6), 1 << 20); SEAM(base + 5); }
        if (IN(base + 6)) { REPS(base + 6) {
            pg8::Gemm g{HA, (const pg8::bf16_t*)(OPQ(args.ws) + WS_FFNW + l * FFNW_STRIDE), M, 2 * FF, D, D}; pg8::Sched S; S.init(last ? 32 : 36, 2 * FF / 256, G, wg, last ? 1 : 0); S.set_tail(D / 64);
            pg8::EpiUp E{(pg8::bf16_t*)(OPQ(args.ws) + WS_HFF), FF, (unsigned*)(OPQ(args.ws) + WS_CTL) + CW_SPLIT + l * 128, OPQ(args.ws) + WS_YP, (LAS unsigned*)(lds + MISC_OFF + 4), 1 << S.Ssh};
            if (SITE(4)) pg8::gemm_phase<pg8::EpiUp, pg8::Sched, true, true>(lds, g, S, E);
            PULL(tr_need(base + 7), 1 << 20);
            } SEAM(base + 6);
        }
        if (IN(base + 7)) { REPS(base + 7) {
#pragma unroll 1
            for (int pass = 0; pass < (last ? 1 : 2); ++pass) {
                pg8::Gemm g{(const pg8::bf16_t*)(OPQ(args.ws) + WS_HFF), (const pg8::bf16_t*)(OPQ(args.ws) + WS_FFNW + l * FFNW_STRIDE + FFNW_W2), M, D, FF, FF}; pg8::Sched S; S.init(32, D / 256, G, wg, 1);
                pg8::EpiY E{(pg8::bf16_t*)(OPQ(args.ws) + WS_Y), nullptr, D};
                if (pass) { const int cp = wg >> 5, sl = wg & 3, Ks = FF / 4; g.A += sl * Ks; g.Bt += sl * Ks; g.K = Ks; S.init_one(wg < 128, 9 * cp, (wg >> 2) & 7);
                    E.P = (float*)(OPQ(args.ws) + WS_YP) + (ptrdiff_t)sl * (NB * LC) * D + (ptrdiff_t)(cp - 9 * cp) * 256 * D; }
                if (SITE(5)) pg8::gemm_phase<pg8::EpiY, pg8::Sched, true, true>(lds, g, S, E);
            }
            if (!last && wg >= 128) PULL(tr_need(base + 9), Q_DN);
            } SEAM(base + 7);
        }
        if (IN(base + 8)) { FRESH_TID(); if (SITE(7)) resid_phase<1>(args, l, lds, tid, wave, lane, wg, G); if (!last) PULL(tr_need(base + 9), 1 << 20); SEAM(base + 8); }
    }
#undef IN
#undef SEAM
}

#ifndef MK_ONE_LAUNCH
#define MK_ONE_LAUNCH 0
#endif
extern "C" void kernel_launch(void* const* d_in, const int* in_sizes, int n_in, void* d_out, int out_size, void* d_ws, size_t ws_size, hipStream_t stream) {
    static int grid = 0;
    if (grid == 0) {
        if (n_in != 24 || out_size != NB * SEQ * D || ws_size < WS_END) { fprintf(stderr, "kernel_launch: unexpected problem (n_in %d, out %d, ws %zu); nothing launched\n", n_in, out_size, ws_size); grid = -1; return; }
        int dev = 0, cus = 0, per_cu = 0;
        if (hipGetDevice(&dev) != hipSuccess || hipDeviceGetAttribute(&cus, hipDeviceAttributeMultiprocessorCount, dev) != hipSuccess) { grid = -1; return; }
        if (hipFuncSetAttribute((const void*)trunk_fwd, hipFuncAttributeMaxDynamicSharedMemorySize, LDS_BYTES) != hipSuccess) { fprintf(stderr, "kernel_launch: hipFuncSetAttribute failed\n"); grid = -1; return; }
        if (hipOccupancyMaxActiveBlocksPerMultiprocessor(&per_cu, (const void*)trunk_fwd, NTHREADS, LDS_BYTES) != hipSuccess || per_cu < 1) { fprintf(stderr, "kernel_launch: occupancy query says %d\n", per_cu); }
        (void)hipGetLastError();
        grid = cus;
    }
    if (grid < 0) return;
    if (hipMemsetAsync((char*)d_ws + WS_CTL, 0, CTL_ZERO_BYTES, stream) != hipSuccess) return;
    Args a{};
    for (int i = 0; i < 24; ++i) a.in[i] = (const float*)d_in[i];
    a.out = (float*)d_out; a.ws = (unsigned char*)d_ws;
#if MK_ONE_LAUNCH
    a.ph_lo = 0; a.ph_hi = N_PHASES;
    hipLaunchKernelGGL(trunk_fwd, dim3(grid), dim3(NTHREADS), LDS_BYTES, stream, a);
#else
#ifndef HOST_DUP_PHASE
#define HOST_DUP_PHASE (-1)
#endif
#ifndef HOST_DUP_REPS
#define HOST_DUP_REPS 2
#endif
    for (int p = 0; p < N_PHASES; ++p) { if (!phase_exists(p)) continue; a.ph_lo = p; a.ph_hi = p + 1;
        for (int rep = 0; rep < (p == HOST_DUP_PHASE ? HOST_DUP_REPS : 1); ++rep) hipLaunchKernelGGL(trunk_fwd, dim3(grid), dim3(NTHREADS), LDS_BYTES, stream, a); }
#endif
}
```

Before: 4.193 ms.

## Fuse gMLP stats into input GEMM epilogue, bf16 split-K partials, lighter barrier fences

The gMLP input GEMM epilogue now computes per-row partial sum and sum-of-squares for the V half, so the separate gMLP stats phase is removed and the spatial phase reduces these partials into LDS. Split-K partials for the context rows are stored as bf16 instead of fp32, which halves that traffic but lowers precision. Acquire fences in the grid barrier and the split-K combine are replaced by buffer_inv sc1. Other changes include a new row assignment in the residual phase that prefetches context partials, a reshaped GLA output-norm loop, and prefetching of the next V chunk in the gMLP spatial loop. The main risks are numerical error from bf16 partial sums and from computing variance as E[x^2]-mean^2, and weaker memory ordering.

```diff
diff --git a/kernel.hip b/kernel.hip
--- a/kernel.hip
+++ b/kernel.hip
@@ -71,16 +71,16 @@
 };
 struct EpiY {
     static constexpr bool PERM = true, AFTER_DRAIN = false, SPLITK = false;
-    bf16_t* Y; float* P; int ldc;
+    bf16_t* Y; bf16_t* P; int ldc;
     __device__ __forceinline__ void operator()(const f32x4 (&acc)[2][2][4][2], const Unit& u, int wr, int wc, int fr, int fq) const {
         const int row0 = u.pm * BM + wr * 64 + fr, col0 = u.pn * BM + wc * 32 + 8 * fq;
         if (P) {
 #pragma unroll
             for (int ai = 0; ai < 2; ++ai)
 #pragma unroll
-                for (int m = 0; m < 4; ++m) { float* rowp = P + (ptrdiff_t)(row0 + ai * HALF + m * 16) * ldc + col0;
-#pragma unroll
-                    for (int bj = 0; bj < 2; ++bj) { *(f32x4*)(rowp + bj * HALF) = acc[ai][bj][m][0]; *(f32x4*)(rowp + bj * HALF + 4) = acc[ai][bj][m][1]; } }
+                for (int m = 0; m < 4; ++m) { bf16_t* rowp = P + (ptrdiff_t)(row0 + ai * HALF + m * 16) * ldc + col0;
+#pragma unroll
+                    for (int bj = 0; bj < 2; ++bj) *(u32x4*)(rowp + bj * HALF) = pack8(acc[ai][bj][m][0], acc[ai][bj][m][1]); }
         } else {
 #pragma unroll
             for (int ai = 0; ai < 2; ++ai)
@@ -108,9 +108,10 @@
         asm volatile("s_waitcnt vmcnt(0)" ::: "memory");
         __builtin_amdgcn_s_barrier();
         if (tid == 0) {
+            asm volatile("buffer_inv sc1" ::: "memory");
             const unsigned old = __hip_atomic_fetch_add(cnt + u.tile, 1u, __ATOMIC_RELAXED, __HIP_MEMORY_SCOPE_AGENT);
             const unsigned lastw = (old == (unsigned)(S - 1)) ? 1u : 0u;
-            if (lastw) { __builtin_amdgcn_fence(__ATOMIC_ACQUIRE, "agent"); asm volatile("s_waitcnt vmcnt(0)" ::: "memory"); }
+            if (lastw) { asm volatile("s_waitcnt vmcnt(0)" ::: "memory"); }
             *(volatile PG8_LAS unsigned*)flag = lastw;
             asm volatile("s_waitcnt lgkmcnt(0)" ::: "memory");
         }
@@ -221,19 +222,25 @@
 };
 struct EpiGmlpIn {
     static constexpr bool PERM = true, AFTER_DRAIN = false, SPLITK = false;
-    bf16_t *U, *V;
+    bf16_t *U, *V; float* SP;
     __device__ __forceinline__ void operator()(const f32x4 (&acc)[2][2][4][2], const Unit& u, int wr, int wc, int fr, int fq) const {
         const int row0 = u.pm * BM + wr * 64 + fr, pn = u.pn;
-        bf16_t* base = pn < 8 ? U : V; const int col0 = (pn & 7) * BM + wc * 32 + 8 * fq;
+        const bool vhalf = pn >= 8;
+        bf16_t* base = vhalf ? V : U; const int col0 = (pn & 7) * BM + wc * 32 + 8 * fq;
 #pragma unroll
         for (int ai = 0; ai < 2; ++ai)
 #pragma unroll
             for (int m = 0; m < 4; ++m) { bf16_t* rowp = base + (size_t)(row0 + ai * HALF + m * 16) * 2048 + col0;
+                float s1 = 0.f, s2 = 0.f;
 #pragma unroll
                 for (int bj = 0; bj < 2; ++bj) { f32x4 v0, v1;
 #pragma unroll
-                    for (int j = 0; j < 4; ++j) { v0[j] = gelu_tanh_f(acc[ai][bj][m][0][j]); v1[j] = gelu_tanh_f(acc[ai][bj][m][1][j]); }
-                    *(u32x4*)(rowp + bj * HALF) = pack8(v0, v1); } }
+                    for (int j = 0; j < 4; ++j) { v0[j] = gelu_tanh_f(acc[ai][bj][m][0][j]); v1[j] = gelu_tanh_f(acc[ai][bj][m][1][j]); s1 += v0[j] + v1[j]; s2 += v0[j] * v0[j] + v1[j] * v1[j]; }
+                    *(u32x4*)(rowp + bj * HALF) = pack8(v0, v1); }
+                if (vhalf) {
+                    s1 += __shfl_xor(s1, 16); s2 += __shfl_xor(s2, 16); s1 += __shfl_xor(s1, 32); s2 += __shfl_xor(s2, 32);
+                    if (fq == 0) { f32x2 st; st.x = s1; st.y = s2; *(GAS f32x2*)(SP + ((size_t)(row0 + ai * HALF + m * 16) * 32 + (pn - 8) * 4 + wc) * 2) = st; } }
+            }
     }
 };
 
@@ -470,6 +477,7 @@
         if (nloc == 0u) { xcd_barrier_complete(bar, b.x, nloc, nx); b.st[0] = nloc; b.st[1] = nx; }
         const unsigned old = xb_add(&bar[XB_XSUB(b.x)], 1u);
         const unsigned gen = old / nloc;
+        asm volatile("buffer_inv sc1" ::: "memory");
         if (old + 1u == (gen + 1u) * nloc) {
             __builtin_amdgcn_fence(__ATOMIC_RELEASE, "agent");
             asm volatile("s_waitcnt vmcnt(0)" ::: "memory");
@@ -477,12 +485,12 @@
             const unsigned tg = og / nx;
             if (og + 1u == (tg + 1u) * nx) xb_add(&bar[XB_TOPGEN], 1u);
             else XB_SPIN(xb_ld(&bar[XB_TOPGEN]) == tg, bar);
-            __builtin_amdgcn_fence(__ATOMIC_ACQUIRE, "agent");
+            asm volatile("" ::: "memory");
             xb_add(&bar[XB_XGEN(b.x)], 1u);
             asm volatile("s_waitcnt vmcnt(0)" ::: "memory");
         } else {
             XB_SPIN(xb_ld(&bar[XB_XGEN(b.x)]) == gen, bar);
-            __builtin_amdgcn_fence(__ATOMIC_ACQUIRE, "agent");
+            asm volatile("" ::: "memory");
             asm volatile("s_waitcnt vmcnt(0)" ::: "memory");
         }
     }
@@ -671,11 +679,26 @@
 template <int WHICH> __device__ __forceinline__ void resid_phase(const Args& a, int l, LAS unsigned char* lds, int tid, int wave, int lane, int wg, int G) {
     const float* MOD = (const float*)(OPQ(a.ws) + WS_MOD); const float* ng = OPQF(a.in[6]);
     bf16* X = (bf16*)(OPQ(a.ws) + WS_X); const bf16* Y = (const bf16*)(OPQ(a.ws) + WS_Y); bf16* HA = (bf16*)(OPQ(a.ws) + WS_HA);
-    const float* YP = (const float*)(OPQ(a.ws) + WS_YP); const float* xin = OPQF(a.in[0]); const float* cin = OPQF(a.in[2]);
+    const bf16* YP = (const bf16*)(OPQ(a.ws) + WS_YP); const float* xin = OPQF(a.in[0]); const float* cin = OPQF(a.in[2]);
     const bool last = (l == DEPTH - 1), final_out = last && WHICH == 1, from_input = (l == 0 && WHICH == 0);
     LAS float* PAR = (LAS float*)lds;
     for (int rb = wg; rb < 256; rb += G) {
-        const int bb = (rb * 36) / TT;
+        const int bb = rb >> 6, qb = rb & 63;
+        const bool ctxw = !last && wave < 4;
+        const int lat0 = bb * TT + LC + 32 * qb + (last ? 4 * wave : (wave < 4 ? 3 * wave : 12 + 5 * (wave - 4)));
+        const int nr = last ? 4 : (wave < 4 ? 4 : 5);
+        const int rfirst = ctxw ? bb * TT + 4 * qb + wave : lat0, rbase = ctxw ? lat0 - 1 : lat0;
+#define ROW(i) ((i) == 0 ? rfirst : rbase + (i))
+        const int r0 = rfirst;
+        f32x4 x[8], xn[8]; u32x2 yb[8], ybn[8];
+        { const int r = r0; const int b = r / TT, t = r - b * TT;
+          load_xrow(from_input ? input_row(xin, cin, r) : nullptr, X + (size_t)r * D, from_input, lane, x);
+          if (t >= LC) {
+#pragma unroll
+              for (int j = 0; j < 8; ++j) yb[j] = *(const GAS u32x2*)(Y + (size_t)r * D + (64 * j + lane) * 4); }
+          else if (!last) { const bf16* yp = YP + (size_t)(b * LC + t) * D;
+#pragma unroll
+              for (int j = 0; j < 8; ++j) yb[j] = *(const GAS u32x2*)(yp + (64 * j + lane) * 4); } }
         __syncthreads();
 #pragma unroll
         for (int slot = 0; slot < 2; ++slot) { const int mi = slot ? bb : 4; const float* mod = MOD + (size_t)(l * 5 + mi) * (6 * D);
@@ -686,17 +709,11 @@
                 const f32x4 g = *(const GAS f32x4*)(gn + 4 * tid), sc = *(const GAS f32x4*)(modn + (WHICH ? 1 : 4) * D + 4 * tid), sh = *(const GAS f32x4*)(modn + (WHICH ? 0 : 3) * D + 4 * tid);
                 *(LAS f32x4*)(PAR + (slot * 3 + 1) * D + 4 * tid) = g * (1.0f + sc); *(LAS f32x4*)(PAR + (slot * 3 + 2) * D + 4 * tid) = sh; } }
         __syncthreads();
-        int r0, nr; wave_rows(rb, wave, r0, nr);
-        f32x4 x[8], xn[8]; u32x2 yb[8], ybn[8];
-        { const int r = r0; const int b = r / TT, t = r - b * TT;
-          load_xrow(from_input ? input_row(xin, cin, r) : nullptr, X + (size_t)r * D, from_input, lane, x);
-          if (t >= LC) {
-#pragma unroll
-              for (int j = 0; j < 8; ++j) yb[j] = *(const GAS u32x2*)(Y + (size_t)r * D + (64 * j + lane) * 4); } }
 #pragma unroll 1
-        for (int r = r0; r < r0 + nr; ++r) {
+        for (int ri = 0; ri < nr; ++ri) {
+            const int r = ROW(ri);
             const int b = r / TT, t = r - b * TT;
-            if (r + 1 < r0 + nr) { const int rn = r + 1, bn = rn / TT, tn = rn - bn * TT;
+            if (ri + 1 < nr) { const int rn = ROW(ri + 1), bn = rn / TT, tn = rn - bn * TT;
                 load_xrow(from_input ? input_row(xin, cin, rn) : nullptr, X + (size_t)rn * D, from_input, lane, xn);
                 if (tn >= LC) {
 #pragma unroll
@@ -704,11 +721,16 @@
             if (!(last && t < LC)) {
             const LAS float* par = PAR + (t < LC ? 0 : 3 * D);
             f32x4 y[8];
-            if (t < LC) { const float* yp = YP + (size_t)(b * LC + t) * D; load_row8(yp, lane, y);
-#pragma unroll
-                for (int sl = 1; sl < 4; ++sl) { f32x4 pp[8]; load_row8(yp + (size_t)sl * (NB * LC) * D, lane, pp);
-#pragma unroll
-                    for (int j = 0; j < 8; ++j) y[j] += pp[j]; } }
+            if (t < LC) { const bf16* yp = YP + (size_t)(b * LC + t) * D;
+                u32x2 ysl[3][8];
+#pragma unroll
+                for (int sl = 1; sl < 4; ++sl)
+#pragma unroll
+                    for (int j = 0; j < 8; ++j) ysl[sl - 1][j] = *(const GAS u32x2*)(yp + (size_t)sl * (NB * LC) * D + (64 * j + lane) * 4);
+#pragma unroll
+                for (int j = 0; j < 8; ++j) { y[j] = (f32x4){bflo(yb[j].x), bfhi(yb[j].x), bflo(yb[j].y), bfhi(yb[j].y)};
+#pragma unroll
+                    for (int sl = 0; sl < 3; ++sl) y[j] += (f32x4){bflo(ysl[sl][j].x), bfhi(ysl[sl][j].x), bflo(ysl[sl][j].y), bfhi(ysl[sl][j].y)}; } }
             else {
 #pragma unroll
                 for (int j = 0; j < 8; ++j) y[j] = (f32x4){bflo(yb[j].x), bfhi(yb[j].x), bflo(yb[j].y), bfhi(yb[j].y)}; }
@@ -729,6 +751,7 @@
 #pragma unroll
             for (int j = 0; j < 8; ++j) { x[j] = xn[j]; yb[j] = ybn[j]; }
         }
+#undef ROW
     }
 }
 
@@ -949,10 +972,13 @@
 __device__ __forceinline__ void gla_onorm_phase(const Args& a, int slot, bool skip_ctx, int lane, int gw, int ngw) {
     const bf16* OF = (const bf16*)(OPQ(a.ws) + WS_MIX + MIX_GOF); const bf16* OB = (const bf16*)(OPQ(a.ws) + WS_MIX + MIX_GOB); const bf16* OG = (const bf16*)(OPQ(a.ws) + WS_MIX + MIX_GOG);
     const float* og_g = OPQF(a.in[13]) + (size_t)slot * D; bf16* HA = (bf16*)(OPQ(a.ws) + WS_HA);
-    for (int r = gw; r < M; r += ngw) {
-        if (skip_ctx && (r % TT) < LC) continue;
-#pragma unroll
-        for (int hh = 0; hh < 4; ++hh) {
+    const int nit = skip_ctx ? NB * SEQ * 2 : M * 2;
+#pragma unroll 2
+    for (int it = gw; it < nit; it += ngw) {
+        int r = it >> 1; const int h2 = (it & 1) * 2;
+        if (skip_ctx) r = (r >> 11) * TT + LC + (r & (SEQ - 1));
+#pragma unroll
+        for (int hj = 0; hj < 2; ++hj) { const int hh = h2 + hj;
             const size_t off = (size_t)r * D + hh * 512 + 8 * lane;
             const u32x4 f = *(const GAS u32x4*)(OF + off), bk = *(const GAS u32x4*)(OB + off), g = *(const GAS u32x4*)(OG + off);
             float o[8];
@@ -1120,7 +1146,8 @@
     LAS unsigned char* VT = lds;
     LAS unsigned char* WSs = lds + 128 * GM_ST;
     const bf16* U = (const bf16*)(OPQ(a.ws) + WS_MIX + MIX_U); const bf16* V = (const bf16*)(OPQ(a.ws) + WS_MIX + MIX_V);
-    const float* MU = (const float*)(OPQ(a.ws) + WS_STAT); const float* RS = MU + M;
+    const float* SP = (const float*)(OPQ(a.ws) + WS_A32);
+    LAS float* TB = (LAS float*)(lds + 256 * GM_ST);
     const float* lng = OPQF(a.in[19]); const float* lnb = OPQF(a.in[20]); const float* wsp = OPQF(a.in[21]); const float* bs = OPQF(a.in[22]); bf16* HA = (bf16*)(OPQ(a.ws) + WS_HA);
     const int l15 = lane & 15, kq = lane >> 4;
     for (int g = wg & 15; g < 16; g += (G >= 16 ? 16 : G)) {
@@ -1129,14 +1156,26 @@
         __syncthreads();
         for (int e = tid; e < 128 * 32; e += NTHREADS) { const int i = e >> 5, j4 = e & 31; const f32x4 w = *(const GAS f32x4*)(wsp + (size_t)g * 16384 + i * 128 + 4 * j4);
             u32x2 o; o.x = pk2(w[0], w[1]); o.y = pk2(w[2], w[3]); *(LAS u32x2*)(WSs + i * GM_ST + 8 * j4) = o; }
-        for (int n = wg >> 4; n < 72; n += (G >> 4 > 0 ? G >> 4 : 1)) {
+        const int nstep = (G >> 4 > 0 ? G >> 4 : 1);
+        for (int e = tid; e < 5 * 128; e += NTHREADS) { const int k = e >> 7, j = e & 127, n = (wg >> 4) + nstep * k;
+            if (n < 72) { const float* sp = SP + (size_t)(128 * n + j) * 64; float s1 = 0.f, s2 = 0.f;
+#pragma unroll
+                for (int q = 0; q < 16; ++q) { const f32x4 w = *(const GAS f32x4*)(sp + 4 * q); s1 += w.x + w.z; s2 += w.y + w.w; }
+                const float mean = s1 * (1.0f / D), var = fmaxf(s2 * (1.0f / D) - mean * mean, 0.f);
+                TB[2 * e] = mean; TB[2 * e + 1] = 1.0f / sqrtf(var + EPS); } }
+        u32x4 vnx[4]; int pref_n = -1;
+        const int c8t = (tid & 15) * 8;
+        const f32x4 g0 = *(const GAS f32x4*)(lng + C0 + c8t), g1 = *(const GAS f32x4*)(lng + C0 + c8t + 4), b0 = *(const GAS f32x4*)(lnb + C0 + c8t), b1 = *(const GAS f32x4*)(lnb + C0 + c8t + 4);
+        for (int n = wg >> 4, kit = 0; n < 72; n += nstep, ++kit) {
             const int R0 = 128 * n;
             if (skip_ctx && (R0 % TT) < LC) continue;
+            if (pref_n != n) {
+#pragma unroll
+                for (int q = 0; q < 4; ++q) { const int e = tid + NTHREADS * q; vnx[q] = *(const GAS u32x4*)(V + (size_t)(R0 + (e >> 4)) * D + C0 + (e & 15) * 8); } }
             __syncthreads();
 #pragma unroll
             for (int q = 0; q < 4; ++q) { const int e = tid + NTHREADS * q, j = e >> 4, c8 = (e & 15) * 8;
-                const u32x4 vv = *(const GAS u32x4*)(V + (size_t)(R0 + j) * D + C0 + c8); const float mu = MU[R0 + j], rs = RS[R0 + j];
-                const f32x4 g0 = *(const GAS f32x4*)(lng + C0 + c8), g1 = *(const GAS f32x4*)(lng + C0 + c8 + 4), b0 = *(const GAS f32x4*)(lnb + C0 + c8), b1 = *(const GAS f32x4*)(lnb + C0 + c8 + 4);
+                const u32x4 vv = vnx[q]; const float mu = TB[2 * (kit * 128 + j)], rs = TB[2 * (kit * 128 + j) + 1];
 #pragma unroll
                 for (int k = 0; k < 4; ++k) { const float x0 = (bflo(vv[k]) - mu) * rs, x1 = (bfhi(vv[k]) - mu) * rs;
                     const float ga = k < 2 ? g0[2 * k] : g1[2 * k - 4], gb = k < 2 ? g0[2 * k + 1] : g1[2 * k - 3], ba_ = k < 2 ? b0[2 * k] : b1[2 * k - 4], bb = k < 2 ? b0[2 * k + 1] : b1[2 * k - 3];
@@ -1144,6 +1183,10 @@
                     *(LAS unsigned short*)(VT + (c8 + 2 * k) * GM_ST + sw) = (unsigned short)f2bf(x0 * ga + ba_);
                     *(LAS unsigned short*)(VT + (c8 + 2 * k + 1) * GM_ST + sw) = (unsigned short)f2bf(x1 * gb + bb); } }
             __syncthreads();
+            { const int nn = n + nstep; pref_n = -1;
+              if (nn < 72 && !(skip_ctx && ((128 * nn) % TT) < LC)) { pref_n = nn;
+#pragma unroll
+                  for (int q = 0; q < 4; ++q) { const int e = tid + NTHREADS * q; vnx[q] = *(const GAS u32x4*)(V + (size_t)(128 * nn + (e >> 4)) * D + C0 + (e & 15) * 8); } } }
             bf16x8v Bf[4];
 #pragma unroll
             for (int ks = 0; ks < 4; ++ks) Bf[ks] = *(const LAS bf16x8v*)(WSs + (16 * wave + l15) * GM_ST + (32 * ks + 8 * kq) * 2);
@@ -1170,7 +1213,7 @@
 #endif
 #define REPS(p) for (int rep_ = 0; rep_ < (((p) == DUP_PHASE) ? 2 : 1); ++rep_)
 constexpr int N_PHASES = 2 + 9 * DEPTH;
-__host__ __device__ constexpr bool phase_exists(int p) { if (p < 2) return true; const int q = (p - 2) % 9, kind = ((p - 2) / 9) % 3; return !((q == 2 && kind == 1) || (q == 3 && kind != 0)); }
+__host__ __device__ constexpr bool phase_exists(int p) { if (p < 2) return true; const int q = (p - 2) % 9, kind = ((p - 2) / 9) % 3; return !((q == 2 && kind == 1) || (q == 3 && kind != 0) || (q == 1 && kind == 2)); }
 
 __global__ void __launch_bounds__(NTHREADS, 2) trunk_fwd(Args args) {
     extern __shared__ __attribute__((aligned(16))) unsigned char lds_raw[];
@@ -1210,16 +1253,16 @@
                 if (SITE(1)) pg8::gemm_phase<pg8::EpiSwaIn, pg8::Sched, true, true>(lds, g, S, E);
             } else {
                 pg8::Gemm g{HA, (const pg8::bf16_t*)(OPQ(args.ws) + WS_GMW), M, GM_N, D, D}; pg8::Sched S; S.init(M / 256, GM_N / 256, G, wg, 0);
-                pg8::EpiGmlpIn E{(pg8::bf16_t*)(OPQ(args.ws) + WS_MIX + MIX_U), (pg8::bf16_t*)(OPQ(args.ws) + WS_MIX + MIX_V)};
+                pg8::EpiGmlpIn E{(pg8::bf16_t*)(OPQ(args.ws) + WS_MIX + MIX_U), (pg8::bf16_t*)(OPQ(args.ws) + WS_MIX + MIX_V), (float*)(OPQ(args.ws) + WS_A32)};
                 if (SITE(2)) pg8::gemm_phase<pg8::EpiGmlpIn, pg8::Sched, true, true>(lds, g, S, E);
             }
             { const int nun = 36 * (kind == 0 ? GLA_NP / 256 : (kind == 1 ? SWA_N / 256 : GM_N / 256)); if (LIGHT(nun)) { const int li = wg - (nun % G); if (!last && li < 64) { FRESH_TID(); adaln_unit(args, lds, tid, wave, lane, l + 1, li); } PULL(tr_need(base + 6 + REACH), Q_IN); } }
             } SEAM(base + 0);
         }
-        if (IN(base + 1)) { FRESH_TID(); REPS(base + 1) {
+        if (IN(base + 1) && kind != 2) { FRESH_TID(); REPS(base + 1) {
             if (kind == 0) gla_prep_phase(args, slot, lds, tid, wave, lane, wg, G);
             else if (kind == 1) swa_attn_phase(args, last, lds, tid, wave, lane, wg, G);
-            else gmlp_stats_phase(args, last, lane, gw, ngw);
+            else {   }
             __syncthreads(); } SEAM(base + 1);
         }
         if (IN(base + 2) && kind != 1) { FRESH_TID(); REPS(base + 2) {
@@ -1238,7 +1281,7 @@
                 pg8::Gemm g{HA, (const pg8::bf16_t*)(OPQ(args.ws) + wo), M, D, D, D}; pg8::Sched S; S.init(32, D / 256, G, wg, 1);
                 pg8::EpiY E{(pg8::bf16_t*)(OPQ(args.ws) + WS_Y), nullptr, D};
                 if (pass) { const int cp = wg >> 5, sl = wg & 3, Ks = D / 4; g.A += sl * Ks; g.Bt += sl * Ks; g.K = Ks; S.init_one(wg < 128, 9 * cp, (wg >> 2) & 7);
-                    E.P = (float*)(OPQ(args.ws) + WS_YP) + (ptrdiff_t)sl * (NB * LC) * D + (ptrdiff_t)(cp - 9 * cp) * 256 * D; }
+                    E.P = (pg8::bf16_t*)(OPQ(args.ws) + WS_YP) + (ptrdiff_t)sl * (NB * LC) * D + (ptrdiff_t)(cp - 9 * cp) * 256 * D; }
                 if (SITE(3)) pg8::gemm_phase<pg8::EpiY, pg8::Sched, true, true>(lds, g, S, E);
             }
             if (!last && wg >= 128) PULL(tr_need(base + 6 + REACH), Q_WO);
@@ -1258,7 +1301,7 @@
                 pg8::Gemm g{(const pg8::bf16_t*)(OPQ(args.ws) + WS_HFF), (const pg8::bf16_t*)(OPQ(args.ws) + WS_FFNW + l * FFNW_STRIDE + FFNW_W2), M, D, FF, FF}; pg8::Sched S; S.init(32, D / 256, G, wg, 1);
                 pg8::EpiY E{(pg8::bf16_t*)(OPQ(args.ws) + WS_Y), nullptr, D};
                 if (pass) { const int cp = wg >> 5, sl = wg & 3, Ks = FF / 4; g.A += sl * Ks; g.Bt += sl * Ks; g.K = Ks; S.init_one(wg < 128, 9 * cp, (wg >> 2) & 7);
-                    E.P = (float*)(OPQ(args.ws) + WS_YP) + (ptrdiff_t)sl * (NB * LC) * D + (ptrdiff_t)(cp - 9 * cp) * 256 * D; }
+                    E.P = (pg8::bf16_t*)(OPQ(args.ws) + WS_YP) + (ptrdiff_t)sl * (NB * LC) * D + (ptrdiff_t)(cp - 9 * cp) * 256 * D; }
                 if (SITE(5)) pg8::gemm_phase<pg8::EpiY, pg8::Sched, true, true>(lds, g, S, E);
             }
             if (!last && wg >= 128) PULL(tr_need(base + 9), Q_DN);
```

Measured after the change: 4.146 ms. About the same (-1.1%).
